# Performance work log

Hardware: AMD Instinct MI355X
Metric: run time of the kernel (lower is better)

Reference implementation:

```python
"""Hybrid diffusion / flow-matching backbone: one inference step (context pass + denoising step).

Trunk of DEPTH layers shared by both request groups. Every layer:
  x += 1/2 * gate1 * SwiGLU(mod(RMSNorm(x)))                      (macaron half FFN 1)
  x += gate2 * W_out[mixers(mod(RMSNorm(x)) @ W_in)]              (token mixing)
  x += 1/2 * gate3 * SwiGLU(mod(RMSNorm(x)))                      (macaron half FFN 2)
with mod(h) = h * (1 + scale) + shift, (shift, scale, gate) x 3 = SiLU(cond) @ ada_w[l] + ada_b[l].
Even layers: multi-scale pooling mixer (A, 4 channel groups) || bidirectional gated DeltaNet (B, 6 heads).
Odd layers:  chunked gMLP spatial gating (C, 6 head groups) || 2-D Fourier mixing (D, 4 channel groups).
Context tokens use cond = c_ctx and read only context; latent tokens use cond = c, carry a 2-D sin-cos
grid position embedding, and their DeltaNet scans (each direction) start from that direction's final
context state. All other mixers treat context and latent as separate sequences.

Inputs
  x_prompt    (BATCH, SEQ, D_MODEL)            context tokens of BATCH new requests
  x_sample    (DEC_BATCH, DEC_SEQ, D_MODEL)    noisy latent tokens (row = t // GRID_W, col = t % GRID_W)
  state_delta (DEC_BATCH, N_EVEN, 2, DN_HEADS, DN_DK, DN_DV)  cached final context scan states of the
              DeltaNet mixer of each even layer (axis 2: 0 = forward scan, 1 = backward scan), PAST_LEN ctx tokens
  c           (DEC_BATCH, D_MODEL)             conditioning vector of each denoising request
  c_ctx       (D_MODEL,)                       learned conditioning vector for context tokens
  weights     (see setup_inputs)
Outputs: tuple (y_prompt, y_sample, new_state_delta)
  y_prompt        (BATCH, SEQ, D_MODEL)
  y_sample        (DEC_BATCH, DEC_SEQ, D_MODEL)
  new_state_delta (BATCH, N_EVEN, 2, DN_HEADS, DN_DK, DN_DV)
"""
import math
import jax, jax.numpy as jnp
from jax import lax

D_MODEL = 1024
BATCH = 16
SEQ = 256
DEPTH = 4
DEC_BATCH = 2
DEC_SEQ = 1024

GRID_W = 64
EPS = 1e-6
D_FF = 2816
N_MOD = 9
N_EVEN = (DEPTH + 1) // 2
N_ODD = DEPTH // 2
POOL_SIZES = (2, 4, 8, 16)
POOL_GROUPS = 4
POOL_CH = 64
A_W = POOL_GROUPS * POOL_CH
DN_HEADS = 6
DN_DK = 128
DN_DV = 128
DN_CONV = 3
DN_CHUNK = 64
QK_W = DN_HEADS * DN_DK
B_W = DN_HEADS * DN_DV
CONV_CH = 2 * QK_W + B_W
P_EVEN = A_W + CONV_CH + B_W + 4 * DN_HEADS
O_EVEN = A_W + B_W
SGU_CHUNK = 128
SGU_HEADS = 6
SGU_CH = 128
C_W = SGU_HEADS * SGU_CH
FN_GROUPS = 4
FN_CH = 64
F_W = FN_GROUPS * FN_CH
P_ODD = 2 * C_W + F_W
O_ODD = C_W + F_W


F32 = jnp.float32


def _rms_norm(x, w):
    xf = x.astype(F32)
    y = xf * lax.rsqrt(jnp.mean(xf * xf, axis=-1, keepdims=True) + EPS)
    return (y * w.astype(F32)).astype(x.dtype)


def _modulate(h, shift, scale):
    return h * (1 + scale) + shift


def _swiglu(h, w_gate, w_up, w_down):
    return (jax.nn.silu(h @ w_gate) * (h @ w_up)) @ w_down


def _l2norm(x):
    return x * lax.rsqrt(jnp.sum(x * x, axis=-1, keepdims=True) + EPS)


def _grid_pos_embed(n_tok, dtype):
    rows = n_tok // GRID_W
    r = jnp.broadcast_to(jnp.arange(rows, dtype=F32)[:, None], (rows, GRID_W)).reshape(-1)
    col = jnp.broadcast_to(jnp.arange(GRID_W, dtype=F32)[None, :], (rows, GRID_W)).reshape(-1)
    quarter = D_MODEL // 4
    freq = jnp.exp(-math.log(10000.0) * jnp.arange(quarter, dtype=F32) / quarter)

    def emb(p):
        ang = p[:, None] * freq[None, :]
        return jnp.concatenate([jnp.sin(ang), jnp.cos(ang)], axis=-1)

    return jnp.concatenate([emb(r), emb(col)], axis=-1).astype(dtype)


def _pool_mixer(p, w, scale):
    bn, n, _ = p.shape
    pf = p.astype(F32).reshape(bn, n, POOL_GROUPS, POOL_CH)
    csum = jnp.concatenate([jnp.zeros_like(pf[:, :1]), jnp.cumsum(pf, axis=1)], axis=1)
    t = jnp.arange(n)
    outs = []
    for gi, size in enumerate(POOL_SIZES):
        lo = jnp.clip(t - size // 2, 0, n)
        hi = jnp.clip(t + size // 2, 0, n)
        cnt = (hi - lo).astype(F32)[None, :, None]
        cg = csum[:, :, gi]
        outs.append((cg[:, hi] - cg[:, lo]) / cnt - pf[:, :, gi])
    d = jnp.stack(outs, axis=2)
    y = jnp.einsum('blgc,gce->blge', d, w.astype(F32)).reshape(bn, n, A_W)
    return (y * scale.astype(F32)).astype(p.dtype)


def _short_conv(x, w):
    n = x.shape[1]
    pad = DN_CONV // 2
    xp = jnp.pad(x, ((0, 0), (pad, pad), (0, 0)))
    y = xp[:, 0:n] * w[0]
    for tap in range(1, DN_CONV):
        y = y + xp[:, tap:tap + n] * w[tap]
    return y


def _gated_delta_chunked(q, k, v, g, beta, s0):
    bn, n, nh, dk = q.shape
    dv = v.shape[-1]
    nc = n // DN_CHUNK
    cs = DN_CHUNK

    def chunks(t):
        t = t.reshape((bn, nc, cs, nh) + t.shape[3:])
        return jnp.moveaxis(t, 3, 1)

    q, k, v, g, beta = (chunks(t) for t in (q, k, v, g, beta))
    q = q * (dk ** -0.5)
    gc = jnp.cumsum(g, axis=-1)
    idx = jnp.arange(cs)
    lower = idx[:, None] >= idx[None, :]
    strict = idx[:, None] > idx[None, :]
    decay = jnp.exp(jnp.where(lower, gc[..., :, None] - gc[..., None, :], -jnp.inf))
    kb = k * beta[..., None]
    m = jnp.where(strict, jnp.einsum('bhnik,bhnjk->bhnij', kb, k) * decay, 0.0)
    eye = jnp.eye(cs, dtype=F32)
    tinv = lax.linalg.triangular_solve(eye + m, jnp.broadcast_to(eye, m.shape),
                                       left_side=True, lower=True)
    u = tinv @ (v * beta[..., None])
    w = tinv @ (kb * jnp.exp(gc)[..., None])
    a_intra = jnp.einsum('bhnik,bhnjk->bhnij', q, k) * decay
    q_dec = q * jnp.exp(gc)[..., None]
    k_dec = k * jnp.exp(gc[..., -1:] - gc)[..., None]
    g_last = jnp.exp(gc[..., -1])

    def step(s, inp):
        q_i, k_i, u_i, w_i, a_i, gl_i = inp
        v_new = u_i - w_i @ s
        o = q_i @ s + a_i @ v_new
        s = s * gl_i[..., None, None] + jnp.einsum('bhck,bhcv->bhkv', k_i, v_new)
        return s, o

    xs = tuple(jnp.moveaxis(t, 2, 0) for t in (q_dec, k_dec, u, w, a_intra, g_last))
    s_final, o = lax.scan(step, s0, xs)
    o = jnp.moveaxis(jnp.moveaxis(o, 0, 2), 1, 3).reshape(bn, n, nh, dv)
    return o, s_final


def _deltanet_mixer(qkv, z, b_f, b_b, a_f, a_b, conv_w, a_log, dt_bias, norm_w, s0):
    bn, n, _ = qkv.shape
    hq = jax.nn.silu(_short_conv(qkv.astype(F32), conv_w.astype(F32)))
    q, k, v = jnp.split(hq, [QK_W, 2 * QK_W], axis=-1)
    q = _l2norm(q.reshape(bn, n, DN_HEADS, DN_DK))
    k = _l2norm(k.reshape(bn, n, DN_HEADS, DN_DK))
    v = v.reshape(bn, n, DN_HEADS, DN_DV)
    a_log = a_log.astype(F32)
    dt_bias = dt_bias.astype(F32)
    s0 = s0.astype(F32)
    g_f = -jnp.exp(a_log[0]) * jax.nn.softplus(a_f.astype(F32) + dt_bias[0])
    g_b = -jnp.exp(a_log[1]) * jax.nn.softplus(a_b.astype(F32) + dt_bias[1])
    beta_f = jax.nn.sigmoid(b_f.astype(F32))
    beta_b = jax.nn.sigmoid(b_b.astype(F32))
    o_f, s_f = _gated_delta_chunked(q, k, v, g_f, beta_f, s0[:, 0])
    rev = lambda t: jnp.flip(t, axis=1)
    o_b, s_b = _gated_delta_chunked(rev(q), rev(k), rev(v), rev(g_b), rev(beta_b), s0[:, 1])
    o = o_f + rev(o_b)
    o = o * lax.rsqrt(jnp.mean(o * o, axis=-1, keepdims=True) + EPS) * norm_w.astype(F32)
    o = o * jax.nn.silu(z.astype(F32).reshape(bn, n, DN_HEADS, DN_DV))
    return o.reshape(bn, n, B_W).astype(qkv.dtype), jnp.stack([s_f, s_b], axis=1)


def _sgu_mixer(uv, norm_w, w_s, b_s):
    bn, n, _ = uv.shape
    u, v = jnp.split(jax.nn.gelu(uv), 2, axis=-1)
    vf = v.astype(F32)
    mu = jnp.mean(vf, axis=-1, keepdims=True)
    var = jnp.mean(jnp.square(vf - mu), axis=-1, keepdims=True)
    vn = (vf - mu) * lax.rsqrt(var + EPS) * norm_w.astype(F32)
    vn = vn.reshape(bn, n // SGU_CHUNK, SGU_CHUNK, SGU_HEADS, SGU_CH)
    mixed = jnp.einsum('hps,bnshc->bnphc', w_s.astype(F32), vn) + b_s.astype(F32).T[:, :, None]
    return u * mixed.reshape(bn, n, C_W).astype(u.dtype)


def _fourier_mixer(f, w):
    bn, n, _ = f.shape
    ff = f.astype(F32).reshape(bn, n, FN_GROUPS, FN_CH)
    spec = jnp.fft.fft2(ff, axes=(1, 3), norm='ortho').real
    y = jnp.einsum('blgc,gce->blge', spec, w.astype(F32)).reshape(bn, n, F_W)
    return y.astype(f.dtype)


def _trunk(x, cond, init_state, ffn1_norm, ffn1_w_gate, ffn1_w_up, ffn1_w_down, mix_norm,
           ffn2_norm, ffn2_w_gate, ffn2_w_up, ffn2_w_down, ada_w, ada_b, ev_w_in, ev_w_out,
           pool_w, pool_scale, dn_conv_w, dn_a_log, dn_dt_bias, dn_norm_w, od_w_in, od_w_out,
           sgu_norm, sgu_w, sgu_b, fnet_w, final_norm):
    ev_splits = [A_W, A_W + CONV_CH, A_W + CONV_CH + B_W, A_W + CONV_CH + B_W + DN_HEADS,
                 A_W + CONV_CH + B_W + 2 * DN_HEADS, A_W + CONV_CH + B_W + 3 * DN_HEADS]
    final_states = []
    for l in range(DEPTH):
        mod = (jax.nn.silu(cond) @ ada_w[l] + ada_b[l])[:, None, :]
        sh1, sc1, g1, sh2, sc2, g2, sh3, sc3, g3 = jnp.split(mod, N_MOD, axis=-1)
        h = _modulate(_rms_norm(x, ffn1_norm[l]), sh1, sc1)
        x = x + 0.5 * g1 * _swiglu(h, ffn1_w_gate[l], ffn1_w_up[l], ffn1_w_down[l])
        h = _modulate(_rms_norm(x, mix_norm[l]), sh2, sc2)
        if l % 2 == 0:
            e = l // 2
            p_a, qkv, z, b_f, b_b, a_f, a_b = jnp.split(h @ ev_w_in[e], ev_splits, axis=-1)
            y_a = _pool_mixer(p_a, pool_w[e], pool_scale[e])
            y_b, s_fin = _deltanet_mixer(qkv, z, b_f, b_b, a_f, a_b, dn_conv_w[e], dn_a_log[e],
                                         dn_dt_bias[e], dn_norm_w[e], init_state[:, e])
            final_states.append(s_fin)
            mix = jnp.concatenate([y_a, y_b], axis=-1) @ ev_w_out[e]
        else:
            j = l // 2
            uv, f = jnp.split(h @ od_w_in[j], [2 * C_W], axis=-1)
            y_c = _sgu_mixer(uv, sgu_norm[j], sgu_w[j], sgu_b[j])
            y_d = _fourier_mixer(f, fnet_w[j])
            mix = jnp.concatenate([y_c, y_d], axis=-1) @ od_w_out[j]
        x = x + g2 * mix
        h = _modulate(_rms_norm(x, ffn2_norm[l]), sh3, sc3)
        x = x + 0.5 * g3 * _swiglu(h, ffn2_w_gate[l], ffn2_w_up[l], ffn2_w_down[l])
    return _rms_norm(x, final_norm), jnp.stack(final_states, axis=1)


def setup_inputs(seed: int = 0) -> dict:
    key = jax.random.key(seed)
    ks = iter(jax.random.split(key, 40))

    def nrm(shape, scale):
        return jax.random.normal(next(ks), shape, F32) * scale

    def gain(shape):
        return 1.0 + 0.02 * jax.random.normal(next(ks), shape, F32)

    d = D_MODEL
    a_log = jnp.log(jax.random.uniform(next(ks), (N_EVEN, 2, DN_HEADS), F32, 1.0, 16.0))
    dt = jnp.exp(jax.random.uniform(next(ks), (N_EVEN, 2, DN_HEADS), F32)
                 * (math.log(0.1) - math.log(0.001)) + math.log(0.001))
    dt_bias = dt + jnp.log(-jnp.expm1(-dt))
    return {
        'x_prompt': nrm((BATCH, SEQ, d), 1.0),
        'x_sample': nrm((DEC_BATCH, DEC_SEQ, d), 1.0),
        'state_delta': nrm((DEC_BATCH, N_EVEN, 2, DN_HEADS, DN_DK, DN_DV), DN_DK ** -0.5),
        'c': nrm((DEC_BATCH, d), 1.0),
        'c_ctx': nrm((d,), 1.0),
        'ffn1_norm': gain((DEPTH, d)),
        'ffn1_w_gate': nrm((DEPTH, d, D_FF), d ** -0.5),
        'ffn1_w_up': nrm((DEPTH, d, D_FF), d ** -0.5),
        'ffn1_w_down': nrm((DEPTH, D_FF, d), D_FF ** -0.5),
        'mix_norm': gain((DEPTH, d)),
        'ffn2_norm': gain((DEPTH, d)),
        'ffn2_w_gate': nrm((DEPTH, d, D_FF), d ** -0.5),
        'ffn2_w_up': nrm((DEPTH, d, D_FF), d ** -0.5),
        'ffn2_w_down': nrm((DEPTH, D_FF, d), D_FF ** -0.5),
        'ada_w': nrm((DEPTH, d, N_MOD * d), 0.5 * d ** -0.5),
        'ada_b': nrm((DEPTH, N_MOD * d), 0.02),
        'ev_w_in': nrm((N_EVEN, d, P_EVEN), d ** -0.5),
        'ev_w_out': nrm((N_EVEN, O_EVEN, d), O_EVEN ** -0.5),
        'pool_w': nrm((N_EVEN, POOL_GROUPS, POOL_CH, POOL_CH), POOL_CH ** -0.5),
        'pool_scale': gain((N_EVEN, A_W)),
        'dn_conv_w': nrm((N_EVEN, DN_CONV, CONV_CH), DN_CONV ** -0.5),
        'dn_a_log': a_log,
        'dn_dt_bias': dt_bias,
        'dn_norm_w': gain((N_EVEN, DN_DV)),
        'od_w_in': nrm((N_ODD, d, P_ODD), d ** -0.5),
        'od_w_out': nrm((N_ODD, O_ODD, d), O_ODD ** -0.5),
        'sgu_norm': gain((N_ODD, C_W)),
        'sgu_w': nrm((N_ODD, SGU_HEADS, SGU_CHUNK, SGU_CHUNK), SGU_CHUNK ** -0.5),
        'sgu_b': nrm((N_ODD, SGU_HEADS, SGU_CHUNK), 0.02),
        'fnet_w': nrm((N_ODD, FN_GROUPS, FN_CH, FN_CH), FN_CH ** -0.5),
        'final_norm': gain((d,)),
    }


def reference(x_prompt, x_sample, state_delta, c, c_ctx, ffn1_norm, ffn1_w_gate, ffn1_w_up,
              ffn1_w_down, mix_norm, ffn2_norm, ffn2_w_gate, ffn2_w_up, ffn2_w_down, ada_w, ada_b,
              ev_w_in, ev_w_out, pool_w, pool_scale, dn_conv_w, dn_a_log, dn_dt_bias, dn_norm_w,
              od_w_in, od_w_out, sgu_norm, sgu_w, sgu_b, fnet_w, final_norm):
    weights = (ffn1_norm, ffn1_w_gate, ffn1_w_up, ffn1_w_down, mix_norm, ffn2_norm, ffn2_w_gate,
               ffn2_w_up, ffn2_w_down, ada_w, ada_b, ev_w_in, ev_w_out, pool_w, pool_scale,
               dn_conv_w, dn_a_log, dn_dt_bias, dn_norm_w, od_w_in, od_w_out, sgu_norm, sgu_w,
               sgu_b, fnet_w, final_norm)
    zero_state = jnp.zeros((x_prompt.shape[0], N_EVEN, 2, DN_HEADS, DN_DK, DN_DV), F32)
    y_prompt, new_state_delta = _trunk(x_prompt, c_ctx[None, :], zero_state, *weights)
    x_lat = x_sample + _grid_pos_embed(x_sample.shape[1], x_sample.dtype)[None]
    y_sample, _ = _trunk(x_lat, c, state_delta, *weights)
    return (y_prompt, y_sample, new_state_delta)
```

## Files before the change

### kernel.hip

```cpp
#include <hip/hip_runtime.h>
#include <cstdio>
#include <cstdint>

#ifndef ONE_LAUNCH
#define ONE_LAUNCH 1
#endif

#define GAS __attribute__((address_space(1)))
#define LAS __attribute__((address_space(3)))
#define CAS __attribute__((address_space(4)))
typedef unsigned short bf16;
typedef float f32x4 __attribute__((ext_vector_type(4)));
typedef float f32x2 __attribute__((ext_vector_type(2)));
typedef short bf16x8 __attribute__((ext_vector_type(8)));
typedef unsigned u32x4 __attribute__((ext_vector_type(4)));
typedef unsigned u32x2 __attribute__((ext_vector_type(2)));

constexpr int D = 1024, NCTX = 4096, NLAT = 2048, M = 6144, FF = 2816, DEPTH = 4;
constexpr int CTX_B = 16, CTX_L = 256, LAT_B = 2, LAT_L = 1024;
constexpr int NUP = 2 * FF;
constexpr int P_EVEN = 3352, P_EVEN_PAD = 3584, P_ODD = 1792;
constexpr int LDP = 3584;
constexpr int NH = 6, DK = 128;
constexpr float EPS = 1e-6f;
constexpr int NSEQ = CTX_B + LAT_B;

constexpr size_t MiB = 1u << 20;
constexpr size_t WS_CTL = 0, CTL_BYTES = 1 * MiB;
constexpr size_t WS_MOD = 1 * MiB;
constexpr size_t WS_WUP = 2 * MiB, WUP_SZ = 11 * MiB;
constexpr size_t WS_WDN = 90 * MiB, WDN_SZ = 5632 * 1024;
constexpr size_t WS_EVIN = 134 * MiB, EVIN_SZ = 7 * MiB;
constexpr size_t WS_EVOUT = 148 * MiB, SQ_SZ = 2 * MiB;
constexpr size_t WS_ODIN = 152 * MiB, ODIN_SZ = 4 * MiB;
constexpr size_t WS_ODOUT = 160 * MiB;
constexpr size_t WS_X = 164 * MiB;
constexpr size_t WS_HN = 188 * MiB;
constexpr size_t WS_HH = 200 * MiB;
constexpr size_t WS_P = 233 * MiB;
constexpr size_t WS_Y = 317 * MiB;
constexpr size_t WS_QN = 329 * MiB, WS_KN = 347 * MiB, WS_VV = 365 * MiB, WS_OF = 383 * MiB, WS_OB = 401 * MiB;
constexpr size_t WS_AG = 419 * MiB, WS_BT = 420 * MiB;
constexpr size_t WS_ZR = 421 * MiB, WS_ZI = 427 * MiB, WS_SPEC = 433 * MiB;
constexpr size_t WS_DW = 439 * MiB, WS_DQ = 457 * MiB, WS_DAI = 475 * MiB, WS_DKT = 484 * MiB, WS_DUT = 502 * MiB, WS_DGL = 520 * MiB;
constexpr size_t WS_BIAS = 521 * MiB;
constexpr size_t WS_END = 522 * MiB;

constexpr size_t CTL_ST_OFF = 262144;
constexpr size_t CTL_SS_OFF = 524288;
constexpr int NBMAX = 5632;
constexpr size_t WS_SGUW = 1 * MiB + 512 * 1024;
constexpr int CW_GXCC = 8192;
constexpr int CW_GCNT = 16384;
constexpr int CW_BAR = 4096;

constexpr int LDS_MAIN = 160768;
constexpr int LDS_MISC = LDS_MAIN;
constexpr int LDS_BYTES = LDS_MAIN + 1024;

__device__ __forceinline__ float wave_sum(float v) {
#pragma unroll
    for (int o = 1; o < 64; o <<= 1) v += __shfl_xor(v, o);
    return v;
}
typedef __bf16 bf16x2_t __attribute__((ext_vector_type(2)));
__device__ __forceinline__ unsigned pk2(float lo, float hi) { const f32x2 v = {lo, hi}; const bf16x2_t b = __builtin_convertvector(v, bf16x2_t); return __builtin_bit_cast(unsigned, b); }
__device__ __forceinline__ unsigned f2bf(float f) { return pk2(f, 0.f) & 0xffffu; }
__device__ __forceinline__ float rcp_f(float x) { return __builtin_amdgcn_rcpf(x); }
__device__ __forceinline__ float rsq_f(float x) { return __builtin_amdgcn_rsqf(x); }
__device__ __forceinline__ float silu_f(float x) { return x * rcp_f(1.f + __expf(-x)); }
__device__ __forceinline__ float sigmoid_f(float x) { return rcp_f(1.f + __expf(-x)); }
__device__ __forceinline__ float gelu_tanh(float x) { const float u2 = 1.5957691216057308f * (x + 0.044715f * x * x * x); return x * rcp_f(1.f + __expf(-u2)); }
__device__ __forceinline__ float softplus_f(float x) { return x > 20.f ? x : log1pf(expf(x)); }
__device__ __forceinline__ int cond_of_row(int r) { return r < NCTX ? 0 : (r < NCTX + LAT_L ? 1 : 2); }
__device__ __forceinline__ void seq_of_row(int r, int& s0, int& L) { if (r < NCTX) { s0 = r & ~(CTX_L - 1); L = CTX_L; } else { s0 = NCTX + ((r - NCTX) & ~(LAT_L - 1)); L = LAT_L; } }

#define XB_TMO      128
#define XB_XCNT(j)  (256  + 64 * (j))
#define XB_XSUB(j)  (1280 + 64 * (j))
#define XB_XGEN(j)  (2304 + 64 * (j))
#define XB_TOP      3328
#define XB_TOPGEN   3392
#define XCD_BAR_WORDS 3456
#define XB_SPIN_CAP (1u << 18)
__device__ __forceinline__ unsigned xb_ld(unsigned* p)              { return __hip_atomic_load(p, __ATOMIC_RELAXED, __HIP_MEMORY_SCOPE_AGENT); }
__device__ __forceinline__ unsigned xb_add(unsigned* p, unsigned v) { return __hip_atomic_fetch_add(p, v, __ATOMIC_RELAXED, __HIP_MEMORY_SCOPE_AGENT); }
__device__ __forceinline__ unsigned xb_xcc_id() { return (unsigned)__builtin_amdgcn_s_getreg((3 << 11) | 20) & 0xFu; }
#define XB_SPIN(cond, bar) do { unsigned _sp = 0; while (cond) { __builtin_amdgcn_s_sleep(1); \
    if ((++_sp & 255u) == 0u) { if (xb_ld(&(bar)[XB_TMO])) break; if (_sp > XB_SPIN_CAP) { atomicAdd(&(bar)[XB_TMO], 1u); break; } } } } while (0)
struct XcdBarrier { unsigned* bar; unsigned x; volatile LAS unsigned* st; };
__device__ __forceinline__ XcdBarrier xcd_barrier_post(unsigned* bar, volatile LAS unsigned* st) {
    XcdBarrier b; b.bar = bar; b.x = xb_xcc_id(); b.st = st;
    if (threadIdx.x == 0) (void)xb_add(&bar[XB_XCNT(b.x)], 1u);
    return b;
}
__device__ __forceinline__ void xcd_barrier_complete(unsigned* bar, unsigned x, unsigned& nloc, unsigned& nx) {
    const unsigned G = gridDim.x * gridDim.y * gridDim.z;
    unsigned sum, cnt, mine, sp = 0u;
    for (;;) {
        sum = 0u; cnt = 0u; mine = 0u;
#pragma unroll
        for (unsigned j = 0; j < 16; ++j) { const unsigned c = xb_ld(&bar[XB_XCNT(j)]); sum += c; cnt += (c > 0u) ? 1u : 0u; mine = (j == x) ? c : mine; }
        if (sum == G) break;
        __builtin_amdgcn_s_sleep(1);
        if ((++sp & 255u) == 0u) { if (xb_ld(&bar[XB_TMO])) break; if (sp > XB_SPIN_CAP) { atomicAdd(&bar[XB_TMO], 1u); break; } }
    }
    nloc = mine > 0u ? mine : 1u; nx = cnt > 0u ? cnt : 1u;
}
__device__ __forceinline__ void xcd_barrier(const XcdBarrier& b) {
    asm volatile("s_waitcnt vmcnt(0)" ::: "memory");
    __syncthreads();
    if (threadIdx.x == 0) {
        unsigned* bar = b.bar;
        __builtin_amdgcn_s_waitcnt(0);
        unsigned nloc = b.st[0], nx = b.st[1];
        if (nloc == 0u) { xcd_barrier_complete(bar, b.x, nloc, nx); b.st[0] = nloc; b.st[1] = nx; }
        const unsigned old = xb_add(&bar[XB_XSUB(b.x)], 1u);
        const unsigned gen = old / nloc;
        if (old + 1u == (gen + 1u) * nloc) {
            __builtin_amdgcn_fence(__ATOMIC_RELEASE, "agent");
            asm volatile("s_waitcnt vmcnt(0)" ::: "memory");
            const unsigned og = xb_add(&bar[XB_TOP], 1u);
            const unsigned tg = og / nx;
            if (og + 1u == (tg + 1u) * nx) xb_add(&bar[XB_TOPGEN], 1u);
            else XB_SPIN(xb_ld(&bar[XB_TOPGEN]) == tg, bar);
            __builtin_amdgcn_fence(__ATOMIC_ACQUIRE, "agent");
            xb_add(&bar[XB_XGEN(b.x)], 1u);
            asm volatile("s_waitcnt vmcnt(0)" ::: "memory");
        } else {
            XB_SPIN(xb_ld(&bar[XB_XGEN(b.x)]) == gen, bar);
            __builtin_amdgcn_fence(__ATOMIC_ACQUIRE, "agent");
            asm volatile("s_waitcnt vmcnt(0)" ::: "memory");
        }
    }
    __syncthreads();
}

__device__ __forceinline__ void group_barrier(unsigned* ctl, int group) {
    asm volatile("s_waitcnt vmcnt(0)" ::: "memory");
    __syncthreads();
    if (threadIdx.x == 0) {
        unsigned* cnt = ctl + CW_GCNT + 64 * group;
        __builtin_amdgcn_s_waitcnt(0);
        const unsigned old = xb_add(cnt, 1u), target = (old / 8u + 1u) * 8u;
        unsigned sp = 0;
        while (xb_ld(cnt) < target) { __builtin_amdgcn_s_sleep(1); if (++sp > (1u << 22)) break; }
        __builtin_amdgcn_fence(__ATOMIC_ACQUIRE, "agent");
        asm volatile("s_waitcnt vmcnt(0)" ::: "memory");
    }
    __syncthreads();
}
struct Args { const float* in[31]; float* out; unsigned char* ws; int ph_lo, ph_hi; };
enum { I_XP = 0, I_XS, I_STATE, I_C, I_CCTX, I_F1N, I_F1G, I_F1U, I_F1D, I_MIXN, I_F2N, I_F2G, I_F2U, I_F2D, I_ADAW, I_ADAB, I_EVIN, I_EVOUT,
       I_POOLW, I_POOLS, I_CONVW, I_ALOG, I_DTB, I_DNNW, I_ODIN, I_ODOUT, I_SGUN, I_SGUW, I_SGUB, I_FNETW, I_FINN };

struct Frame {
    LAS unsigned char* lds;
    int tid, lane, wave, vcu, G;
    bool grp;
    const CAS Args* a;
};

#define DS_READ128(dst, addr) asm volatile("ds_read_b128 %0, %1" : "=v"(dst) : "v"((unsigned)(addr)))
__device__ __forceinline__ void lgkm_wait(int n) {
    switch (n) { case 0: asm volatile("s_waitcnt lgkmcnt(0)" ::: "memory"); break; case 1: asm volatile("s_waitcnt lgkmcnt(1)" ::: "memory"); break;
                 case 2: asm volatile("s_waitcnt lgkmcnt(2)" ::: "memory"); break; case 3: asm volatile("s_waitcnt lgkmcnt(3)" ::: "memory"); break;
                 case 4: asm volatile("s_waitcnt lgkmcnt(4)" ::: "memory"); break; case 5: asm volatile("s_waitcnt lgkmcnt(5)" ::: "memory"); break;
                 case 6: asm volatile("s_waitcnt lgkmcnt(6)" ::: "memory"); break; default: asm volatile("s_waitcnt lgkmcnt(7)" ::: "memory"); break; }
}
__device__ __forceinline__ void vm_wait(int n) {
    switch (n) { case 0: asm volatile("s_waitcnt vmcnt(0)" ::: "memory"); break; case 4: asm volatile("s_waitcnt vmcnt(4)" ::: "memory"); break;
                 case 5: asm volatile("s_waitcnt vmcnt(5)" ::: "memory"); break; case 6: asm volatile("s_waitcnt vmcnt(6)" ::: "memory"); break;
                 case 7: asm volatile("s_waitcnt vmcnt(7)" ::: "memory"); break; case 8: asm volatile("s_waitcnt vmcnt(8)" ::: "memory"); break;
                 case 9: asm volatile("s_waitcnt vmcnt(9)" ::: "memory"); break; default: asm volatile("s_waitcnt vmcnt(0)" ::: "memory"); break; }
}
template <int NFRAG, class Epi>
__device__ __forceinline__ void gemm_tile(LAS unsigned char* lds, const int tid, const bf16* A, const bf16* Bt, int K, int row0, int col0, const Epi& E) {
    constexpr int BN = 32 * NFRAG, NPB = BN / 8, A_BYTES = 192 * 128, B_BYTES = BN * 128, STAGE = A_BYTES + B_BYTES, NBI = (NPB + 7) / 8;
    constexpr int NS = (3 * STAGE <= LDS_MAIN) ? 3 : 2;
    static_assert(NS * STAGE <= LDS_MAIN, "LDS");
    const int lane = tid & 63, wid = __builtin_amdgcn_readfirstlane(tid >> 6), wm = wid >> 1, wn = wid & 1, fr = lane & 15, fq = lane >> 4;
    const int r = lane >> 3, slot = lane & 7;
    const int srow = wid * 8 + r;
    const int chunk = slot ^ ((srow >> 1) & 7);
    const char* gA = (const char*)(A + (size_t)(row0 + srow) * K) + chunk * 16;
    const char* gB = (const char*)(Bt + (size_t)(col0 + srow) * K) + chunk * 16;
    const size_t pstep = (size_t)64 * K * 2;
    const int nt = K / 64;
    const int nbw = (NPB - wid + 7) / 8;
    const unsigned ldsb = (unsigned)(uintptr_t)lds;
    const int rowA0 = wm * 48 + fr, rowB0 = wn * NFRAG * 16 + fr;
    int offA[2], offB[2];
#pragma unroll
    for (int kk = 0; kk < 2; ++kk) {
        offA[kk] = rowA0 * 128 + (((kk * 4 + fq) ^ ((rowA0 >> 1) & 7)) << 4);
        offB[kk] = A_BYTES + rowB0 * 128 + (((kk * 4 + fq) ^ ((rowB0 >> 1) & 7)) << 4);
    }
    f32x4 acc[3][NFRAG];
#pragma unroll
    for (int i = 0; i < 3; ++i)
#pragma unroll
        for (int j = 0; j < NFRAG; ++j) acc[i][j] = (f32x4){0.f, 0.f, 0.f, 0.f};
    typename Epi::template Hold<NFRAG> hold;
    E.template preload<NFRAG>(hold, row0 + wm * 48 + fr, col0 + wn * NFRAG * 16 + fq * 4, tid, row0, col0);

#define GEMM_STAGE(buf, t) do { LAS unsigned char* sA_ = lds + (buf) * STAGE + wid * 1024; \
        _Pragma("unroll") for (int i_ = 0; i_ < 3; ++i_) \
            __builtin_amdgcn_global_load_lds((const unsigned*)(gA + i_ * pstep + (size_t)(t) * 128), (LAS unsigned*)(sA_ + i_ * 8192), 16, 0, 0); \
        _Pragma("unroll") for (int i_ = 0; i_ < NBI; ++i_) if (wid + 8 * i_ < NPB) \
            __builtin_amdgcn_global_load_lds((const unsigned*)(gB + i_ * pstep + (size_t)(t) * 128), (LAS unsigned*)(sA_ + A_BYTES + i_ * 8192), 16, 0, 0); } while (0)

    GEMM_STAGE(0, 0);
    if (NS == 3) GEMM_STAGE(1, 1);
    int sbuf = 0;
    for (int t = 0; t < nt; ++t) {
        if (NS == 3) {
            if (t + 1 < nt) { if (nbw == NBI) vm_wait(3 + NBI); else vm_wait(3 + NBI - 1); } else vm_wait(0);
            __builtin_amdgcn_s_barrier();
            if (t + 2 < nt) { const int nb_ = (sbuf >= 1) ? sbuf - 1 : 2; GEMM_STAGE(nb_, t + 2); }
        } else {
            asm volatile("s_waitcnt vmcnt(0)" ::: "memory");
            __syncthreads();
            if (t + 1 < nt) GEMM_STAGE((t + 1) & 1, t + 1);
        }
        {
            const unsigned sbo = (unsigned)sbuf * STAGE;
            const unsigned aA0 = ldsb + sbo + offA[0], aA1 = ldsb + sbo + offA[1], aB0 = ldsb + sbo + offB[0], aB1 = ldsb + sbo + offB[1];
            bf16x8 af[2][3], bq[4];
#pragma unroll
            for (int mf = 0; mf < 3; ++mf) { DS_READ128(af[0][mf], aA0 + mf * 2048); }
#pragma unroll
            for (int mf = 0; mf < 3; ++mf) { DS_READ128(af[1][mf], aA1 + mf * 2048); }
            constexpr int TOT = 2 * NFRAG;
#pragma unroll
            for (int f = 0; f < 3; ++f) { DS_READ128(bq[f], aB0 + f * 2048); }
#pragma unroll
            for (int f = 0; f < TOT; ++f) {
                if (f + 3 < TOT) { const int g = f + 3; DS_READ128(bq[g & 3], ((g >= NFRAG) ? aB1 + (g - NFRAG) * 2048 : aB0 + g * 2048)); }
                const int outstanding = (f + 3 < TOT) ? 3 : (TOT - 1 - f);
                lgkm_wait(outstanding);
                asm volatile("" : "+v"(bq[f & 3]));
                __builtin_amdgcn_sched_barrier(0);
                const int kk = (f >= NFRAG) ? 1 : 0, nf = f - kk * NFRAG;
#pragma unroll
                for (int mf = 0; mf < 3; ++mf) acc[mf][nf] = __builtin_amdgcn_mfma_f32_16x16x32_bf16(bq[f & 3], af[kk][mf], acc[mf][nf], 0, 0, 0);
            }
        }
        sbuf = (sbuf + 1 == NS) ? 0 : sbuf + 1;
    }
#undef GEMM_STAGE
    __syncthreads();
    E.template stage<NFRAG>(hold, (LAS float*)lds, tid);
    __syncthreads();
    E.template operator()<NFRAG>(acc, hold, row0 + wm * 48 + fr, col0 + wn * NFRAG * 16 + fq * 4, fq, (const LAS float*)lds, wm * 48 + fr, wn * NFRAG * 16 + fq * 4);
    asm volatile("s_waitcnt vmcnt(0)" ::: "memory");
    __syncthreads();
}

template <int RB, int PITCH>
__device__ __forceinline__ void image_store(const LAS unsigned char* img, unsigned char* dst, size_t ldb, int lane) {
    constexpr int CPR = RB / 16, TOT = 48 * CPR;
#pragma unroll
    for (int j = 0; j < (TOT + 63) / 64; ++j) {
        const int ci = lane + 64 * j;
        if (ci < TOT) { const int r = ci / CPR, ch = ci - r * CPR; *(u32x4*)(dst + (size_t)r * ldb + ch * 16) = *(const LAS u32x4*)(img + r * PITCH + ch * 16); }
    }
}
struct Pre { const float* ss; const float* bias; };
struct PreHold { float rs, b[3]; };
__device__ __forceinline__ void pre_fetch(const Pre& p, PreHold& h, int tid, int row0, int col0, int BN) {
    h.rs = (tid < 192) ? p.ss[row0 + tid] : 0.f;
#pragma unroll
    for (int q = 0; q < 3; ++q) { const int i = tid + 512 * q; const int c = i / BN, j = i - c * BN; h.b[q] = (i < 3 * BN) ? p.bias[c * NBMAX + col0 + j] : 0.f; }
}
__device__ __forceinline__ void pre_write(const PreHold& h, LAS float* sc, int tid, int BN) {
    if (tid < 192) sc[tid] = rsq_f(h.rs * (1.f / D) + EPS);
#pragma unroll
    for (int q = 0; q < 3; ++q) { const int i = tid + 512 * q; if (i < 3 * BN) sc[256 + i] = h.b[q]; }
}
struct EpiUp {
    bf16* H; Pre pre;
    template <int NFRAG> struct Hold { PreHold ph; };
    template <int NFRAG> __device__ __forceinline__ void preload(Hold<NFRAG>& h, int, int, int tid, int row0, int col0) const { pre_fetch(pre, h.ph, tid, row0, col0, 32 * NFRAG); }
    template <int NFRAG> __device__ __forceinline__ void stage(const Hold<NFRAG>& h, LAS float* sc, int tid) const { pre_write(h.ph, sc, tid, 32 * NFRAG); }
    template <int NFRAG> __device__ __forceinline__ void operator()(f32x4 (&acc)[3][NFRAG], const Hold<NFRAG>&, int row, int colq, int fq, const LAS float* sc, int lrow, int lcol) const {
        constexpr int RB = 16 * NFRAG;
        const int wm = lrow / 48, wn = lcol / (16 * NFRAG), fr = lrow - wm * 48;
        LAS unsigned char* img = (LAS unsigned char*)sc + 8192 + (wm * 2 + wn) * (48 * RB);
#pragma unroll
        for (int mf = 0; mf < 3; ++mf) {
            const int rr = row + mf * 16; const float rs = sc[lrow + mf * 16];
            const LAS float* bp = sc + 256 + cond_of_row(rr) * (32 * NFRAG) + lcol;
#pragma unroll
            for (int nf = 0; nf < NFRAG; ++nf) {
                const f32x4 v = acc[mf][nf] * rs + *(const LAS f32x4*)(bp + nf * 16);
                *(LAS unsigned*)(img + (mf * 16 + fr) * RB + nf * 16 + fq * 4) = pk2(silu_f(v[0]) * v[2], silu_f(v[1]) * v[3]);
            }
        }
        const int lane = fq * 16 + fr;
        bf16* hb = H + (size_t)(row - fr) * FF + ((colq - fq * 4) >> 1);
#pragma unroll
        for (int j = 0; j < (48 * NFRAG + 63) / 64; ++j) {
            const int ci = lane + 64 * j;
            if (ci < 48 * NFRAG) { const int r = ci / NFRAG, ch = ci - r * NFRAG; *(u32x4*)(hb + (size_t)r * FF + ch * 8) = *(const LAS u32x4*)(img + r * RB + ch * 16); }
        }
    }
};
struct EpiRes {
    float* X; const float* mod; int layer, gidx; float scale;
    bf16* XS; float* ssn; const float* nwn; int ln, wn;
    template <int NFRAG> struct Hold { f32x4 xv[3][NFRAG]; float g, c; };
    template <int NFRAG> __device__ __forceinline__ void preload(Hold<NFRAG>& h, int row, int colq, int tid, int, int col0) const {
        constexpr int BN = 32 * NFRAG; static_assert(3 * BN <= 512, "one vector element per thread");
#pragma unroll
        for (int mf = 0; mf < 3; ++mf)
#pragma unroll
            for (int nf = 0; nf < NFRAG; ++nf) h.xv[mf][nf] = *(const f32x4*)(X + (size_t)(row + mf * 16) * D + colq + nf * 16);
        const int c = tid / BN, j = tid - c * BN; h.g = 0.f; h.c = 0.f;
        if (tid < 3 * BN) {
            h.g = mod[((size_t)(layer * 3 + c) * 9 + gidx) * 1024 + col0 + j] * scale;
            h.c = nwn[col0 + j] * (mod[((size_t)(ln * 3 + c) * 9 + wn * 3 + 1) * 1024 + col0 + j] + 1.0f);
        }
    }
    template <int NFRAG> __device__ __forceinline__ void stage(const Hold<NFRAG>& h, LAS float* sc, int tid) const {
        constexpr int BN = 32 * NFRAG;
        if (tid < 3 * BN) { sc[256 + tid] = h.g; sc[256 + 3 * BN + tid] = h.c; }
    }
    template <int NFRAG> __device__ __forceinline__ void operator()(f32x4 (&acc)[3][NFRAG], const Hold<NFRAG>& h, int row, int colq, int fq, const LAS float* sc, int lrow, int lcol) const {
        constexpr int BN = 32 * NFRAG, RBX = 64 * NFRAG, RBS = 32 * NFRAG, PX = RBX + 16, PS = RBS + 16;
        const int wm = lrow / 48, wn = lcol / (16 * NFRAG), fr = lrow - wm * 48, lane = fq * 16 + fr;
        LAS unsigned char* imx = (LAS unsigned char*)sc + 8192 + (wm * 2 + wn) * (48 * PX);
        u32x2 hsw[3][NFRAG];
#pragma unroll
        for (int mf = 0; mf < 3; ++mf) {
            const int rr = row + mf * 16, cnd = cond_of_row(rr);
            const LAS float* gp = sc + 256 + cnd * BN + lcol; const LAS float* cp = sc + 256 + 3 * BN + cnd * BN + lcol;
            float ssq = 0.f;
#pragma unroll
            for (int nf = 0; nf < NFRAG; ++nf) {
                const f32x4 x = h.xv[mf][nf] + acc[mf][nf] * *(const LAS f32x4*)(gp + nf * 16);
                *(LAS f32x4*)(imx + (mf * 16 + fr) * PX + nf * 64 + fq * 16) = x;
                if (ssn) {
                    const f32x4 hs = x * *(const LAS f32x4*)(cp + nf * 16);
                    hsw[mf][nf].x = pk2(hs[0], hs[1]); hsw[mf][nf].y = pk2(hs[2], hs[3]);
                    ssq += (x[0] * x[0] + x[1] * x[1]) + (x[2] * x[2] + x[3] * x[3]);
                }
            }
            if (ssn) { ssq += __shfl_xor(ssq, 16); ssq += __shfl_xor(ssq, 32); if (fq == 0) atomicAdd(ssn + rr, ssq); }
        }
        const size_t o0 = (size_t)(row - fr) * D + (colq - fq * 4);
        image_store<RBX, PX>(imx, (unsigned char*)(X + o0), (size_t)D * 4, lane);
        if (ssn) {
#pragma unroll
            for (int mf = 0; mf < 3; ++mf)
#pragma unroll
                for (int nf = 0; nf < NFRAG; ++nf) *(LAS u32x2*)(imx + (mf * 16 + fr) * PS + nf * 32 + fq * 8) = hsw[mf][nf];
            image_store<RBS, PS>(imx, (unsigned char*)(XS + o0), (size_t)D * 2, lane);
        }
    }
};
struct EpiStore {
    bf16* P; float* GT; Pre pre;
    template <int NFRAG> struct Hold { PreHold ph; };
    template <int NFRAG> __device__ __forceinline__ void preload(Hold<NFRAG>& h, int, int, int tid, int row0, int col0) const { pre_fetch(pre, h.ph, tid, row0, col0, 32 * NFRAG); }
    template <int NFRAG> __device__ __forceinline__ void stage(const Hold<NFRAG>& h, LAS float* sc, int tid) const { pre_write(h.ph, sc, tid, 32 * NFRAG); }
    template <int NFRAG> __device__ __forceinline__ void operator()(f32x4 (&acc)[3][NFRAG], const Hold<NFRAG>&, int row, int colq, int fq, const LAS float* sc, int lrow, int lcol) const {
        constexpr int RB = 32 * NFRAG, PB = RB + 16;
        const int wm = lrow / 48, wn = lcol / (16 * NFRAG), fr = lrow - wm * 48, lane = fq * 16 + fr;
        LAS unsigned char* img = (LAS unsigned char*)sc + 8192 + (wm * 2 + wn) * (48 * PB);
#pragma unroll
        for (int mf = 0; mf < 3; ++mf) {
            const int rr = row + mf * 16; const float rs = sc[lrow + mf * 16];
            const LAS float* bp = sc + 256 + cond_of_row(rr) * (32 * NFRAG) + lcol;
#pragma unroll
            for (int nf = 0; nf < NFRAG; ++nf) {
                const f32x4 v = acc[mf][nf] * rs + *(const LAS f32x4*)(bp + nf * 16);
                const int c = colq + nf * 16;
                u32x2 w; w.x = pk2(v[0], v[1]); w.y = pk2(v[2], v[3]);
                *(LAS u32x2*)(img + (mf * 16 + fr) * PB + nf * 32 + fq * 8) = w;
                if (c >= 3328 && c < 3352) *(f32x4*)(GT + (size_t)rr * 24 + (c - 3328)) = v;
            }
        }
        image_store<RB, PB>(img, (unsigned char*)(P + (size_t)(row - fr) * LDP + (colq - fq * 4)), (size_t)LDP * 2, lane);
    }
};

template <int NFRAG, class Epi>
__device__ __forceinline__ void gemm_phase(Frame& F, const bf16* A, const bf16* Bt, int K, int N, const Epi& E) {
    constexpr int BN = 32 * NFRAG;
    const int NT = N / BN, nitems = 32 * NT;
    for (int i = F.vcu; i < nitems; i += F.G) {
        const int panel = (i >> 3) & 31, ct = (i & 7) + 8 * (i >> 8);
        gemm_tile<NFRAG, Epi>(F.lds, F.tid, A, Bt, K, panel * 192, ct * BN, E);
    }
}

__device__ __forceinline__ void transpose_item(const float* W, int K, int N, int ldw, bf16* WT, int mode, LAS float* scr, int item, int lane, const float* shp, float* biasp) {
    const int nblk = (N + 63) / 64, kb = item / nblk, nb = item % nblk, k0 = 64 * kb, n0 = 64 * nb;
    const int lc = (lane & 15) * 4, lr = lane >> 4;
    f32x4 v[16];
#pragma unroll
    for (int i = 0; i < 16; ++i) v[i] = (n0 + lc < N) ? __builtin_nontemporal_load((const f32x4*)(W + (size_t)(k0 + 4 * i + lr) * ldw + n0 + lc)) : (f32x4){0.f, 0.f, 0.f, 0.f};
    float sh0 = 0.f, sh1 = 0.f, sh2 = 0.f;
    if (biasp) { sh0 = shp[k0 + lane]; sh1 = shp[9216 + k0 + lane]; sh2 = shp[2 * 9216 + k0 + lane]; }
#pragma unroll
    for (int i = 0; i < 16; ++i) { LAS float* p = scr + (4 * i + lr) * 65 + lc; p[0] = v[i][0]; p[1] = v[i][1]; p[2] = v[i][2]; p[3] = v[i][3]; }
    asm volatile("s_waitcnt lgkmcnt(0)" ::: "memory");
    const int c = lane & 7;
#pragma unroll
    for (int j = 0; j < 8; ++j) {
        const int nl = (lane >> 3) + 8 * j, n = n0 + nl; const LAS float* s = scr + (8 * c) * 65 + nl;
        u32x4 o; o.x = pk2(s[0 * 65], s[1 * 65]); o.y = pk2(s[2 * 65], s[3 * 65]); o.z = pk2(s[4 * 65], s[5 * 65]); o.w = pk2(s[6 * 65], s[7 * 65]);
        const int dr = (mode == 0) ? n : ((n >> 1) * 4 + (n & 1) + (mode == 2 ? 2 : 0));
        if (n < N) *(u32x4*)(WT + (size_t)dr * K + k0 + 8 * c) = o;
    }
    if (biasp) {
        float b0 = 0.f, b1 = 0.f, b2 = 0.f;
#pragma unroll
        for (int kk = 0; kk < 64; ++kk) {
            const float w = scr[kk * 65 + lane];
            b0 += w * __builtin_bit_cast(float, __builtin_amdgcn_readlane(__builtin_bit_cast(int, sh0), kk));
            b1 += w * __builtin_bit_cast(float, __builtin_amdgcn_readlane(__builtin_bit_cast(int, sh1), kk));
            b2 += w * __builtin_bit_cast(float, __builtin_amdgcn_readlane(__builtin_bit_cast(int, sh2), kk));
        }
        const int n = n0 + lane, dr = (mode == 0) ? n : ((n >> 1) * 4 + (n & 1) + (mode == 2 ? 2 : 0));
        if (n < N) { atomicAdd(biasp + dr, b0); atomicAdd(biasp + NBMAX + dr, b1); atomicAdd(biasp + 2 * NBMAX + dr, b2); }
    }
    asm volatile("s_waitcnt lgkmcnt(0)" ::: "memory");
}

__device__ __forceinline__ void phase_setup(Frame& F) {
    const CAS Args& a = *F.a;
    unsigned char* ws = a.ws;
    {
        LAS float* sc = (LAS float*)F.lds;
        LAS float* red = sc + 3 * 1024;
        for (int i = F.tid; i < 3 * 1024; i += 512) { const int c = i >> 10, k = i & 1023; const float v = (c == 0) ? a.in[I_CCTX][k] : a.in[I_C][(c - 1) * 1024 + k]; sc[i] = silu_f(v); }
        __syncthreads();
        float* mod = (float*)(ws + WS_MOD);
        for (int it = F.vcu; it < 4 * 288; it += F.G) {
            const int l = it / 288, r_ = it % 288, kr = r_ / 36, seg = r_ % 36;
            const int k0 = kr * 128 + F.wave * 16;
            const float* W = a.in[I_ADAW] + (size_t)l * 1024 * 9216 + (size_t)k0 * 9216 + seg * 256 + F.lane * 4;
            f32x4 w[16];
#pragma unroll
            for (int k = 0; k < 16; ++k) w[k] = __builtin_nontemporal_load((const f32x4*)(W + (size_t)k * 9216));
            f32x4 s0 = {0, 0, 0, 0}, s1 = s0, s2 = s0;
#pragma unroll
            for (int k = 0; k < 16; ++k) { s0 += w[k] * sc[k0 + k]; s1 += w[k] * sc[1024 + k0 + k]; s2 += w[k] * sc[2048 + k0 + k]; }
            LAS float* rp = red + (F.wave * 64 + F.lane) * 12;
#pragma unroll
            for (int j = 0; j < 4; ++j) { rp[j] = s0[j]; rp[4 + j] = s1[j]; rp[8 + j] = s2[j]; }
            __syncthreads();
            if (F.tid < 256) {
                const int ln = F.tid >> 2, j = F.tid & 3, n = seg * 256 + F.tid;
#pragma unroll
                for (int c = 0; c < 3; ++c) {
                    float s = 0.f;
#pragma unroll
                    for (int wv = 0; wv < 8; ++wv) s += red[(wv * 64 + ln) * 12 + c * 4 + j];
                    if (kr == 0) s += a.in[I_ADAB][l * 9216 + n];
                    atomicAdd(mod + (size_t)(l * 3 + c) * 9216 + n, s);
                }
            }
            __syncthreads();
        }
        __syncthreads();
    }
    {
        const int gw = F.vcu * 8 + F.wave, NGW = F.G * 8;
        for (int it = gw; it < 2 * NH * 16384 / 512; it += NGW) {
            const float* sp = a.in[I_SGUW] + (size_t)it * 512 + F.lane * 8;
            const f32x4 x0 = *(const f32x4*)sp, x1 = *(const f32x4*)(sp + 4);
            u32x4 o; o.x = pk2(x0[0], x0[1]); o.y = pk2(x0[2], x0[3]); o.z = pk2(x1[0], x1[1]); o.w = pk2(x1[2], x1[3]);
            *(u32x4*)((bf16*)(ws + WS_SGUW) + (size_t)it * 512 + F.lane * 8) = o;
        }
        __syncthreads();
    }
    {
        const int gw = F.vcu * 8 + F.wave, NGW = F.G * 8;
        for (int it = gw; it < 2 * (P_EVEN_PAD - P_EVEN); it += NGW) {
            const int e = it / (P_EVEN_PAD - P_EVEN), rr = P_EVEN + it % (P_EVEN_PAD - P_EVEN);
            u32x4* p = (u32x4*)((bf16*)(ws + WS_EVIN + (size_t)e * EVIN_SZ) + (size_t)rr * D);
            p[F.lane] = (u32x4){0, 0, 0, 0}; p[64 + F.lane] = (u32x4){0, 0, 0, 0};
        }
        float* X = (float*)(ws + WS_X);
        for (int row = gw; row < M; row += NGW) {
            float* xo = X + (size_t)row * D;
            if (row < NCTX) {
                const f32x4* src = (const f32x4*)(a.in[I_XP] + (size_t)row * D);
#pragma unroll
                for (int j = 0; j < 4; ++j) ((f32x4*)xo)[j * 64 + F.lane] = src[j * 64 + F.lane];
            } else {
                const int t = (row - NCTX) & (LAT_L - 1); const float pr = (float)(t >> 6), pc = (float)(t & 63);
                const float* src = a.in[I_XS] + (size_t)(row - NCTX) * D;
#pragma unroll
                for (int j = 0; j < 16; ++j) {
                    const int ch = j * 64 + F.lane, seg = ch >> 8, i = ch & 255;
                    const float freq = expf(-9.210340371976184f * (float)i * (1.0f / 256.0f));
                    const float ang = ((seg < 2) ? pr : pc) * freq;
                    const float pe = (seg & 1) ? cosf(ang) : sinf(ang);
                    xo[ch] = src[ch] + pe;
                }
            }
        }
    }
}

__device__ __forceinline__ const bf16* sub_weight(unsigned char* ws, int s, int& N) {
    const int l = s / 3, which = s % 3, e = l >> 1;
    if (which != 1) { N = NUP; return (const bf16*)(ws + WS_WUP + (size_t)(l * 2 + (which == 2 ? 1 : 0)) * WUP_SZ); }
    if ((l & 1) == 0) { N = P_EVEN_PAD; return (const bf16*)(ws + WS_EVIN + (size_t)e * EVIN_SZ); }
    N = 2048; return (const bf16*)(ws + WS_ODIN + (size_t)e * ODIN_SZ);
}
__device__ __forceinline__ void phase_init(Frame& F) {
    const CAS Args& a = *F.a; unsigned char* ws = a.ws;
    const float* mod = (const float*)(ws + WS_MOD);
    const int gw = F.vcu * 8 + F.wave, NGW = F.G * 8;
    {
        LAS float* T = (LAS float*)F.lds;
        LAS float* wt = T + 64 * 128;
        LAS float* tw = wt + 64 * 65;
        if (F.tid < 64) { tw[F.tid] = cospif((float)F.tid * (1.f / 32.f)); tw[64 + F.tid] = sinpif((float)F.tid * (1.f / 32.f)); }
        __syncthreads();
        for (int it = F.vcu; it < 2 * 4 * 16; it += F.G) {
            const int j = it >> 6, g = (it >> 4) & 3, k0 = (it & 15) * 64;
            const float* Wg = a.in[I_FNETW] + ((size_t)j * 4 + g) * 4096;
            {
                const int c = F.tid >> 3, eb = (F.tid & 7) * 8;
                float ac[8], as[8];
#pragma unroll
                for (int q = 0; q < 8; ++q) { ac[q] = 0.f; as[q] = 0.f; }
                for (int m = 0; m < 64; ++m) {
                    const int idx = (m * c) & 63; const float cs = tw[idx], sn = tw[64 + idx];
                    const f32x4 w0 = *(const f32x4*)(Wg + m * 64 + eb), w1 = *(const f32x4*)(Wg + m * 64 + eb + 4);
#pragma unroll
                    for (int q = 0; q < 4; ++q) { ac[q] += cs * w0[q]; ac[4 + q] += cs * w1[q]; as[q] -= sn * w0[q]; as[4 + q] -= sn * w1[q]; }
                }
#pragma unroll
                for (int q = 0; q < 8; ++q) { T[c * 128 + eb + q] = ac[q] * 0.125f; T[c * 128 + 64 + eb + q] = as[q] * 0.125f; }
                const int kk = F.tid >> 3, c8 = (F.tid & 7) * 8;
                const float* wp = a.in[I_ODIN] + (size_t)j * D * P_ODD + (size_t)(k0 + kk) * P_ODD + 1536 + g * 64 + c8;
                const f32x4 x0 = *(const f32x4*)wp, x1 = *(const f32x4*)(wp + 4);
#pragma unroll
                for (int q = 0; q < 4; ++q) { wt[kk * 65 + c8 + q] = x0[q]; wt[kk * 65 + c8 + 4 + q] = x1[q]; }
            }
            __syncthreads();
            {
                const int col = F.tid & 127, kq = F.tid >> 7;
                float acc[16];
#pragma unroll
                for (int q = 0; q < 16; ++q) acc[q] = 0.f;
                for (int c = 0; c < 64; ++c) {
                    const float t = T[c * 128 + col];
#pragma unroll
                    for (int q = 0; q < 16; ++q) acc[q] += wt[(kq * 16 + q) * 65 + c] * t;
                }
                const int drow = 1536 + ((col < 64) ? (g * 64 + col) : (256 + g * 64 + col - 64));
                bf16* dst = (bf16*)(ws + WS_ODIN + (size_t)j * ODIN_SZ) + (size_t)drow * D + k0 + kq * 16;
                u32x4 o0, o1;
                o0.x = pk2(acc[0], acc[1]); o0.y = pk2(acc[2], acc[3]); o0.z = pk2(acc[4], acc[5]); o0.w = pk2(acc[6], acc[7]);
                o1.x = pk2(acc[8], acc[9]); o1.y = pk2(acc[10], acc[11]); o1.z = pk2(acc[12], acc[13]); o1.w = pk2(acc[14], acc[15]);
                *(u32x4*)dst = o0; *(u32x4*)(dst + 8) = o1;
                const float* shp = (const float*)(ws + WS_MOD) + ((size_t)((2 * j + 1) * 3) * 9 + 3) * 1024 + k0 + kq * 16 + (F.lane & 15);
                const float s0v = shp[0], s1v = shp[9216], s2v = shp[2 * 9216];
                float b0 = 0.f, b1 = 0.f, b2 = 0.f;
#pragma unroll
                for (int q = 0; q < 16; ++q) {
                    b0 += acc[q] * __builtin_bit_cast(float, __builtin_amdgcn_readlane(__builtin_bit_cast(int, s0v), q));
                    b1 += acc[q] * __builtin_bit_cast(float, __builtin_amdgcn_readlane(__builtin_bit_cast(int, s1v), q));
                    b2 += acc[q] * __builtin_bit_cast(float, __builtin_amdgcn_readlane(__builtin_bit_cast(int, s2v), q));
                }
                float* bp = (float*)(ws + WS_BIAS) + (size_t)(3 * (2 * j + 1) + 1) * 3 * NBMAX + drow;
                atomicAdd(bp, b0); atomicAdd(bp + NBMAX, b1); atomicAdd(bp + 2 * NBMAX, b2);
            }
            __syncthreads();
        }
    }
    {
        LAS float* scr = (LAS float*)(F.lds + F.wave * 16640);
        const int gw = F.vcu * 8 + F.wave, NGW = F.G * 8;
        constexpr int IT_G = 16 * 44, IT_D = 44 * 16, IT_EVIN = 16 * 53, IT_SQ = 16 * 16, IT_ODIN = 16 * 24;
        static_assert(IT_G == IT_D, "decode");
        constexpr int PER_FFN = 2 * IT_G + IT_D;
        constexpr int TOT = 8 * PER_FFN + 2 * (IT_EVIN + IT_SQ + IT_ODIN + IT_SQ);
        for (int it = gw; it < TOT; it += NGW) {
            int r = it; const float* W; bf16* WT; int K, N, mode, ldw = 0, sub_s = -1;
            if (r < 8 * PER_FFN) {
                const int f = r / PER_FFN, l = f >> 1, s = f & 1; r -= f * PER_FFN;
                const int sub = r / IT_G; r -= sub * IT_G;
                const int idx = (sub == 0) ? (s ? I_F2G : I_F1G) : ((sub == 1) ? (s ? I_F2U : I_F1U) : (s ? I_F2D : I_F1D));
                W = a.in[idx] + (size_t)l * D * FF;
                WT = (sub == 2) ? (bf16*)(ws + WS_WDN + (size_t)f * WDN_SZ) : (bf16*)(ws + WS_WUP + (size_t)f * WUP_SZ);
                K = (sub == 2) ? FF : D; N = (sub == 2) ? D : FF; mode = (sub == 2) ? 0 : sub + 1;
                if (sub != 2) sub_s = 3 * l + (s ? 2 : 0);
            } else {
                r -= 8 * PER_FFN;
                constexpr int PER_E = IT_EVIN + IT_SQ + IT_ODIN + IT_SQ;
                const int e = r / PER_E; r -= e * PER_E;
                K = D; mode = 0;
                if (r < IT_EVIN) { W = a.in[I_EVIN] + (size_t)e * D * P_EVEN; N = P_EVEN; WT = (bf16*)(ws + WS_EVIN + (size_t)e * EVIN_SZ); sub_s = 3 * (2 * e) + 1; }
                else if (r < IT_EVIN + IT_SQ) { r -= IT_EVIN; W = a.in[I_EVOUT] + (size_t)e * D * D; N = D; WT = (bf16*)(ws + WS_EVOUT + (size_t)e * SQ_SZ); }
                else if (r < IT_EVIN + IT_SQ + IT_ODIN) { r -= IT_EVIN + IT_SQ; W = a.in[I_ODIN] + (size_t)e * D * P_ODD; N = 1536; ldw = P_ODD; WT = (bf16*)(ws + WS_ODIN + (size_t)e * ODIN_SZ); sub_s = 3 * (2 * e + 1) + 1; }
                else { r -= IT_EVIN + IT_SQ + IT_ODIN; W = a.in[I_ODOUT] + (size_t)e * D * D; N = D; WT = (bf16*)(ws + WS_ODOUT + (size_t)e * SQ_SZ); }
            }
            const float* shp = nullptr; float* biasp = nullptr;
            if (sub_s >= 0) { shp = (const float*)(ws + WS_MOD) + ((size_t)((sub_s / 3) * 3) * 9 + (sub_s % 3) * 3) * 1024; biasp = (float*)(ws + WS_BIAS) + (size_t)sub_s * 3 * NBMAX; }
            transpose_item(W, K, N, ldw ? ldw : N, WT, mode, scr, r, F.lane, shp, biasp);
        }
    }
    {
        const float* X = (const float*)(ws + WS_X); bf16* XS = (bf16*)(ws + WS_HN);
        float* ss = (float*)(ws + WS_CTL + CTL_SS_OFF);
        const float* nw = a.in[I_F1N];
        for (int row = gw; row < M; row += NGW) {
            const f32x4* xr = (const f32x4*)(X + (size_t)row * D) + F.lane;
            f32x4 v[4]; float s = 0.f;
#pragma unroll
            for (int j = 0; j < 4; ++j) { v[j] = xr[64 * j]; s += v[j][0] * v[j][0] + v[j][1] * v[j][1] + v[j][2] * v[j][2] + v[j][3] * v[j][3]; }
            s = wave_sum(s);
            if (F.lane == 0) ss[row] = s;
            const float* mb = mod + ((size_t)(0 * 3 + cond_of_row(row)) * 9 + 1) * 1024;
            u32x2* o = (u32x2*)(XS + (size_t)row * D) + F.lane;
#pragma unroll
            for (int j = 0; j < 4; ++j) {
                const int k = (64 * j + F.lane) * 4;
                const f32x4 h = v[j] * *(const f32x4*)(nw + k) * (*(const f32x4*)(mb + k) + 1.0f);
                u32x2 pkd; pkd.x = pk2(h[0], h[1]); pkd.y = pk2(h[2], h[3]);
                o[64 * j] = pkd;
            }
        }
    }
}

__device__ __forceinline__ void phase_final(Frame& F, bool panel_local) {
    const CAS Args& a = *F.a;
    const float* X = (const float*)(a.ws + WS_X);
    const float* nw = a.in[I_FINN];
    const int gw = panel_local ? (F.vcu & 7) * 8 + F.wave : F.vcu * 8 + F.wave, NGW = panel_local ? 64 : F.G * 8;
    const int rbeg = panel_local ? (F.vcu >> 3) * 192 : 0, rend = panel_local ? rbeg + 192 : M;
    for (int row = rbeg + gw; row < rend; row += NGW) {
        const f32x4* xr = (const f32x4*)(X + (size_t)row * D) + F.lane;
        f32x4 v[4]; float s = 0.f;
#pragma unroll
        for (int j = 0; j < 4; ++j) { v[j] = xr[64 * j]; s += v[j][0] * v[j][0] + v[j][1] * v[j][1] + v[j][2] * v[j][2] + v[j][3] * v[j][3]; }
        const float rstd = 1.0f / sqrtf(wave_sum(s) * (1.f / D) + EPS);
        f32x4* o = (f32x4*)(a.out + (size_t)row * D) + F.lane;
#pragma unroll
        for (int j = 0; j < 4; ++j) { const f32x4 w = *(const f32x4*)(nw + (64 * j + F.lane) * 4); o[64 * j] = v[j] * rstd * w; }
    }
}

__device__ __forceinline__ float wave_matvec64(float d, const float* W, int lane) {
    float y = 0.f;
#pragma unroll
    for (int c = 0; c < 64; ++c) { const float dc = __builtin_bit_cast(float, __builtin_amdgcn_readlane(__builtin_bit_cast(int, d), c)); y += dc * W[c * 64 + lane]; }
    return y;
}

__device__ __forceinline__ int perm32(int x) { return (x & ~31) | ((x & 12) << 1) | ((x & 16) >> 2) | (x & 3); }
__device__ __forceinline__ int sw256(int row, int c16) { return row * 256 + ((c16 ^ (row & 15)) << 4); }
__device__ __forceinline__ int sw128(int row, int c8) { return row * 128 + ((c8 ^ ((row >> 1) & 7)) << 4); }
__device__ __forceinline__ int e128(int row, int col) { return sw128(row, col >> 3) + (col & 7) * 2; }
__device__ __forceinline__ void dn_item_decode(int cc, int& row0, int& L, int& c) {
    if (cc < 64) { row0 = (cc >> 2) * CTX_L; L = CTX_L; c = cc & 3; } else { const int q = cc - 64; row0 = NCTX + (q >> 4) * LAT_L; L = LAT_L; c = q & 15; }
}
#define MFMA16(a, b, c) __builtin_amdgcn_mfma_f32_16x16x32_bf16((a), (b), (c), 0, 0, 0)

__device__ __forceinline__ void phase_dn_prep(Frame& F, int e) {
    const CAS Args& a = *F.a;
    const bf16* P = (const bf16*)(a.ws + WS_P); const float* GT = (const float*)(a.ws + WS_AG);
    const float* cw = a.in[I_CONVW] + (size_t)e * 3 * 2304;
    LAS unsigned char* L = F.lds;
    constexpr int CWL = 114688;
    constexpr int KB = 0, QB = 16384, VBT = 32768, KGT = 49152, KDT = 65536, AIo = 81920, MM = 90112, TT = 98304, TN = 106496, MD = 114688, XT = 118784, SM = 139264, VB16 = 140288;
    LAS float* sm = (LAS float*)(L + SM);
    const int wave = F.wave;
    for (int rec = F.vcu; rec < 1152; rec += F.G) {
        int tid_ = F.tid; asm volatile("" : "+v"(tid_));
        const int lane = tid_ & 63, fr = lane & 15, fq = lane >> 4;
        const int dir = rec & 1, h = (rec >> 1) % NH, cc = rec / (2 * NH);
        int row0, Ls, c; dn_item_decode(cc, row0, Ls, c);
        __syncthreads();
        for (int i_ = tid_; i_ < 1152; i_ += 512) { const int part = i_ / 384, r_ = i_ % 384, tap = r_ >> 7, ch = r_ & 127; ((LAS float*)(L + CWL))[i_] = cw[tap * 2304 + part * 768 + h * 128 + ch]; }
        if (wave == 0) {
            const int row = row0 + (dir ? (Ls - 1 - (c * 64 + lane)) : (c * 64 + lane));
            const float araw = GT[(size_t)row * 24 + 12 + dir * 6 + h], braw = GT[(size_t)row * 24 + dir * 6 + h];
            const float al = a.in[I_ALOG][(e * 2 + dir) * 6 + h], dtb = a.in[I_DTB][(e * 2 + dir) * 6 + h];
            float x = -expf(al) * softplus_f(araw + dtb); const float b = sigmoid_f(braw);
#pragma unroll
            for (int o = 1; o < 64; o <<= 1) { const float t = __shfl_up(x, o); if (lane >= o) x += t; }
            const float gl = __shfl(x, 63);
            sm[lane] = x; sm[64 + lane] = b; sm[128 + lane] = expf(x); sm[192 + lane] = expf(gl - x);
            if (lane == 63) ((float*)(a.ws + WS_DGL))[rec] = expf(x);
        }
        __syncthreads();
        {
            const int i = tid_ >> 3, cg = tid_ & 7;
            const int row = row0 + (dir ? (Ls - 1 - (c * 64 + i)) : (c * 64 + i));
            const int tl = row - row0; const bool hp = tl > 0, hn = tl < Ls - 1;
            float kf[16], qf[16], vf[16];
#pragma unroll
            for (int part = 0; part < 3; ++part) {
                const int pc = 256 + part * 768 + h * 128 + cg * 16;
                const bf16* p1 = P + (size_t)row * LDP + pc;
                const LAS float* wl = (const LAS float*)(L + CWL) + part * 384 + cg * 16;
                float out[16];
#pragma unroll
                for (int q8 = 0; q8 < 2; ++q8) {
                    const u32x4 r1 = *(const u32x4*)(p1 + q8 * 8);
                    const u32x4 r0 = hp ? *(const u32x4*)(p1 - LDP + q8 * 8) : (u32x4){0, 0, 0, 0};
                    const u32x4 r2 = hn ? *(const u32x4*)(p1 + LDP + q8 * 8) : (u32x4){0, 0, 0, 0};
                    const unsigned a0[4] = {r0.x, r0.y, r0.z, r0.w}, a1[4] = {r1.x, r1.y, r1.z, r1.w}, a2[4] = {r2.x, r2.y, r2.z, r2.w};
#pragma unroll
                    for (int d = 0; d < 4; ++d) {
#pragma unroll
                        for (int hh = 0; hh < 2; ++hh) {
                            const int j = q8 * 8 + d * 2 + hh;
                            const float x0 = __builtin_bit_cast(float, hh ? (a0[d] & 0xffff0000u) : (a0[d] << 16));
                            const float x1 = __builtin_bit_cast(float, hh ? (a1[d] & 0xffff0000u) : (a1[d] << 16));
                            const float x2 = __builtin_bit_cast(float, hh ? (a2[d] & 0xffff0000u) : (a2[d] << 16));
                            out[j] = silu_f(x0 * wl[j] + x1 * wl[128 + j] + x2 * wl[256 + j]);
                        }
                    }
                }
                if (part < 2) {
                    float ssq = 0.f;
#pragma unroll
                    for (int j = 0; j < 16; ++j) ssq += out[j] * out[j];
                    ssq += __shfl_xor(ssq, 1); ssq += __shfl_xor(ssq, 2); ssq += __shfl_xor(ssq, 4);
                    const float rs = rsq_f(ssq + EPS) * (part == 0 ? 0.08838834764831845f : 1.0f);
#pragma unroll
                    for (int j = 0; j < 16; ++j) { if (part == 0) qf[j] = out[j] * rs; else kf[j] = out[j] * rs; }
                } else {
#pragma unroll
                    for (int j = 0; j < 16; ++j) vf[j] = out[j];
                }
            }
            const float eg = sm[128 + i];
#pragma unroll
            for (int hf = 0; hf < 2; ++hf) {
                u32x4 kk, qq, vv;
                kk.x = pk2(kf[hf * 8 + 0], kf[hf * 8 + 1]); kk.y = pk2(kf[hf * 8 + 2], kf[hf * 8 + 3]); kk.z = pk2(kf[hf * 8 + 4], kf[hf * 8 + 5]); kk.w = pk2(kf[hf * 8 + 6], kf[hf * 8 + 7]);
                qq.x = pk2(qf[hf * 8 + 0], qf[hf * 8 + 1]); qq.y = pk2(qf[hf * 8 + 2], qf[hf * 8 + 3]); qq.z = pk2(qf[hf * 8 + 4], qf[hf * 8 + 5]); qq.w = pk2(qf[hf * 8 + 6], qf[hf * 8 + 7]);
                vv.x = pk2(vf[hf * 8 + 0], vf[hf * 8 + 1]); vv.y = pk2(vf[hf * 8 + 2], vf[hf * 8 + 3]); vv.z = pk2(vf[hf * 8 + 4], vf[hf * 8 + 5]); vv.w = pk2(vf[hf * 8 + 6], vf[hf * 8 + 7]);
                *(LAS u32x4*)(L + KB + sw256(i, cg * 2 + hf)) = kk;
                *(LAS u32x4*)(L + QB + sw256(i, cg * 2 + hf)) = qq;
                *(LAS u32x4*)(L + VB16 + sw256(i, cg * 2 + hf)) = vv;
            }
            bf16* QD = (bf16*)(a.ws + WS_DQ) + (size_t)rec * 8192 + i * 128;
#pragma unroll
            for (int qq = 0; qq < 4; ++qq) {
                const int pos = perm32(cg * 16 + 4 * qq);
                u32x2 w; w.x = pk2(qf[4 * qq] * eg, qf[4 * qq + 1] * eg); w.y = pk2(qf[4 * qq + 2] * eg, qf[4 * qq + 3] * eg);
                *(u32x2*)(QD + pos) = w;
            }
        }
        __syncthreads();
        {
            const int kdl = lane & 15, ipl = lane >> 4;
#pragma unroll 2
            for (int it8 = 0; it8 < 8; ++it8) {
                const int combo = wave * 8 + it8, kd = (combo & 7) * 16 + kdl, i0 = 2 * ((combo >> 3) * 4 + ipl);
                const int a0 = sw256(i0, kd >> 3) + (kd & 7) * 2, a1 = sw256(i0 + 1, kd >> 3) + (kd & 7) * 2;
                const float k0 = __builtin_bit_cast(float, (unsigned)(*(const LAS bf16*)(L + KB + a0)) << 16), k1 = __builtin_bit_cast(float, (unsigned)(*(const LAS bf16*)(L + KB + a1)) << 16);
                const float v0 = __builtin_bit_cast(float, (unsigned)(*(const LAS bf16*)(L + VB16 + a0)) << 16), v1 = __builtin_bit_cast(float, (unsigned)(*(const LAS bf16*)(L + VB16 + a1)) << 16);
                const float be0 = sm[64 + i0], be1 = sm[65 + i0], eg0 = sm[128 + i0], eg1 = sm[129 + i0], ek0 = sm[192 + i0], ek1 = sm[193 + i0];
                *(LAS unsigned*)(L + VBT + e128(kd, i0)) = pk2(v0 * be0, v1 * be1);
                *(LAS unsigned*)(L + KGT + e128(kd, i0)) = pk2(k0 * be0 * eg0, k1 * be1 * eg1);
                *(LAS unsigned*)(L + KDT + e128(kd, perm32(i0))) = pk2(k0 * ek0, k1 * ek1);
            }
        }
        __syncthreads();
        const int mi = wave >> 1;
#pragma unroll
        for (int f = 0; f < 2; ++f) {
            const int nj = (wave & 1) * 2 + f;
            f32x4 kkacc = {0.f, 0.f, 0.f, 0.f}, qkacc = {0.f, 0.f, 0.f, 0.f};
            if (nj <= mi) {
#pragma unroll
                for (int ks = 0; ks < 4; ++ks) {
                    const bf16x8 ak = *(const LAS bf16x8*)(L + KB + sw256(mi * 16 + fr, ks * 4 + fq));
                    const bf16x8 aq = *(const LAS bf16x8*)(L + QB + sw256(mi * 16 + fr, ks * 4 + fq));
                    const bf16x8 bk = *(const LAS bf16x8*)(L + KB + sw256(nj * 16 + fr, ks * 4 + fq));
                    kkacc = MFMA16(ak, bk, kkacc); qkacc = MFMA16(aq, bk, qkacc);
                }
            }
            const int j = nj * 16 + fr, i0 = mi * 16 + 4 * fq; const float gcj = sm[j];
#pragma unroll
            for (int r = 0; r < 4; ++r) {
                const int i = i0 + r; const float dec = (i >= j) ? __expf(sm[i] - gcj) : 0.f;
                const float mv = (i > j) ? (sm[64 + i] * kkacc[r] * dec) : 0.f;
                if (nj <= mi) *(LAS bf16*)(L + MM + e128(i, j)) = (bf16)f2bf(mv);
                if (nj == mi) *(LAS float*)(L + MD + ((mi * 16 + 4 * fq + r) * 16 + fr) * 4) = mv;
                if (nj > mi) *(LAS bf16*)(L + TN + e128(i, j)) = (bf16)0;
                *(LAS bf16*)(L + AIo + e128(i, perm32(j))) = (bf16)f2bf(qkacc[r] * dec);
            }
        }
        __syncthreads();
        if (wave == 0) {
            const int b = lane >> 4, cc_ = lane & 15;
            const LAS float* md = (const LAS float*)(L + MD) + b * 256;
            float T[16];
#pragma unroll
            for (int i = 0; i < 16; ++i) {
                float s = (i == cc_) ? 1.f : 0.f;
#pragma unroll
                for (int jj = 0; jj < i; ++jj) s -= md[i * 16 + jj] * T[jj];
                T[i] = s;
            }
#pragma unroll
            for (int i = 0; i < 16; ++i) *(LAS bf16*)(L + TN + e128(16 * b + i, 16 * b + cc_)) = (bf16)f2bf(T[i]);
#pragma unroll
            for (int hf = 0; hf < 2; ++hf) {
                u32x4 t; t.x = pk2(T[hf * 8 + 0], T[hf * 8 + 1]); t.y = pk2(T[hf * 8 + 2], T[hf * 8 + 3]); t.z = pk2(T[hf * 8 + 4], T[hf * 8 + 5]); t.w = pk2(T[hf * 8 + 6], T[hf * 8 + 7]);
                *(LAS u32x4*)(L + TT + sw128(16 * b + cc_, 2 * b + hf)) = t;
            }
        }
        __syncthreads();
#pragma unroll
        for (int lvl = 1; lvl <= 3; ++lvl) {
            if (wave < 4 - lvl) {
                const int J = wave, I = wave + lvl;
                f32x4 x = {0.f, 0.f, 0.f, 0.f};
                const bf16x8 zero8 = {0, 0, 0, 0, 0, 0, 0, 0};
#pragma unroll
                for (int ks = 0; ks < (lvl == 3 ? 2 : 1); ++ks) {
                    const bf16x8 am = *(const LAS bf16x8*)(L + MM + sw128(16 * I + fr, 2 * J + 4 * ks + fq));
                    bf16x8 bt = *(const LAS bf16x8*)(L + TT + sw128(16 * J + fr, 2 * J + 4 * ks + fq));
                    if (4 * ks + fq >= 2 * lvl) bt = zero8;
                    x = MFMA16(am, bt, x);
                }
                LAS unsigned char* xt = L + XT + wave * 512;
                { u32x2 t; t.x = pk2(x[0], x[1]); t.y = pk2(x[2], x[3]); *(LAS u32x2*)(xt + fr * 32 + fq * 8) = t; }
                const bf16x8 ad = *(const LAS bf16x8*)(L + TN + sw128(16 * I + fr, 2 * I + (fq & 1)));
                bf16x8 bx = *(const LAS bf16x8*)(xt + fr * 32 + (fq & 1) * 16);
                if (fq >= 2) bx = zero8;
                f32x4 t4 = {0.f, 0.f, 0.f, 0.f};
                t4 = MFMA16(ad, bx, t4);
#pragma unroll
                for (int r = 0; r < 4; ++r) *(LAS bf16*)(L + TN + e128(16 * I + 4 * fq + r, 16 * J + fr)) = (bf16)f2bf(-t4[r]);
                { u32x2 t; t.x = pk2(-t4[0], -t4[1]); t.y = pk2(-t4[2], -t4[3]); *(LAS u32x2*)(L + TT + e128(16 * J + fr, 16 * I + 4 * fq)) = t; }
            }
            __syncthreads();
        }
        {
            bf16* UT = (bf16*)(a.ws + WS_DUT) + (size_t)rec * 8192;
            bf16* Wn = (bf16*)(a.ws + WS_DW) + (size_t)rec * 8192;
            const int ui = wave & 3;
#pragma unroll
            for (int f = 0; f < 4; ++f) {
                const int dvf = (wave >> 2) * 4 + f;
                f32x4 acc = {0.f, 0.f, 0.f, 0.f};
#pragma unroll
                for (int ks = 0; ks < 2; ++ks) {
                    const bf16x8 ta = *(const LAS bf16x8*)(L + TN + sw128(ui * 16 + fr, ks * 4 + fq));
                    const bf16x8 vb = *(const LAS bf16x8*)(L + VBT + sw128(dvf * 16 + fr, ks * 4 + fq));
                    acc = MFMA16(ta, vb, acc);
                }
                u32x2 t; t.x = pk2(acc[0], acc[1]); t.y = pk2(acc[2], acc[3]);
                *(u32x2*)(UT + (dvf * 16 + fr) * 64 + ui * 16 + 4 * fq) = t;
            }
#pragma unroll
            for (int f = 0; f < 4; ++f) {
                f32x4 acc = {0.f, 0.f, 0.f, 0.f};
#pragma unroll
                for (int ks = 0; ks < 2; ++ks) {
                    const bf16x8 ka = *(const LAS bf16x8*)(L + KGT + sw128(wave * 16 + fr, ks * 4 + fq));
                    const bf16x8 tb = *(const LAS bf16x8*)(L + TN + sw128(f * 16 + fr, ks * 4 + fq));
                    acc = MFMA16(ka, tb, acc);
                }
                u32x2 t; t.x = pk2(-acc[0], -acc[1]); t.y = pk2(-acc[2], -acc[3]);
                *(u32x2*)(Wn + (f * 16 + fr) * 128 + perm32(wave * 16 + 4 * fq)) = t;
            }
            {
                const int rw = tid_ >> 3, c8 = tid_ & 7;
                *(u32x4*)((unsigned char*)(a.ws + WS_DAI) + (size_t)rec * 8192 + rw * 128 + c8 * 16) = *(const LAS u32x4*)(L + AIo + sw128(rw, c8));
#pragma unroll
                for (int k2 = 0; k2 < 2; ++k2) {
                    const int rr = rw + 64 * k2;
                    *(u32x4*)((unsigned char*)(a.ws + WS_DKT) + (size_t)rec * 16384 + rr * 128 + c8 * 16) = *(const LAS u32x4*)(L + KDT + sw128(rr, c8));
                }
            }
        }
    }
    __syncthreads();
}

__device__ __forceinline__ void phase_dn_scan(Frame& F, int e) {
    const CAS Args& a = *F.a;
    LAS unsigned char* L = F.lds;
    constexpr int BUF = 57344, oW = 0, oQ = 16384, oA = 32768, oK = 40960;
    const int wave = F.wave;
    const unsigned char* gW = (const unsigned char*)(a.ws + WS_DW); const unsigned char* gQ = (const unsigned char*)(a.ws + WS_DQ);
    const unsigned char* gA = (const unsigned char*)(a.ws + WS_DAI); const unsigned char* gK = (const unsigned char*)(a.ws + WS_DKT);
    const bf16* gU = (const bf16*)(a.ws + WS_DUT); const float* gGL = (const float*)(a.ws + WS_DGL);
    for (int it = F.vcu; it < (2 * LAT_B + CTX_B) * 2 * NH; it += F.G) {
        int tid_ = F.tid; asm volatile("" : "+v"(tid_));
        const int lane = tid_ & 63, fr = lane & 15, fq = lane >> 4;
        const int r4 = lane >> 4, s16 = lane & 15, r8 = lane >> 3, s8 = lane & 7;
        int seq, dir, h, half = 0;
        if (it < 2 * LAT_B * 2 * NH) { half = it & 1; const int j = it >> 1; seq = CTX_B + j / (2 * NH); dir = (j / NH) & 1; h = j % NH; }
        else { const int j = it - 2 * LAT_B * 2 * NH; seq = j / (2 * NH); dir = (j / NH) & 1; h = j % NH; }
        const bool lat = seq >= CTX_B;
        const bool active = lat ? (wave < 4) : true;
        const int dvc = (lat ? half * 64 : 0) + (wave & (lat ? 3 : 7)) * 16 + fr;
        const int Ls = lat ? LAT_L : CTX_L, row0 = lat ? NCTX + (seq - CTX_B) * LAT_L : seq * CTX_L, nch = Ls / 64;
        const int cbase = lat ? 64 + (seq - CTX_B) * 16 : seq * 4;
        f32x4 S[8];
        if (lat) {
            const float* s0 = a.in[I_STATE] + ((((size_t)(seq - CTX_B) * 2 + e) * 2 + dir) * NH + h) * 128 * 128;
#pragma unroll
            for (int mf = 0; mf < 8; ++mf)
#pragma unroll
                for (int r = 0; r < 4; ++r) S[mf][r] = s0[(size_t)(mf * 16 + 4 * fq + r) * 128 + dvc];
        } else {
#pragma unroll
            for (int mf = 0; mf < 8; ++mf) S[mf] = (f32x4){0.f, 0.f, 0.f, 0.f};
        }
        float* O = (float*)(a.ws + (dir ? WS_OB : WS_OF));
#define DN_STAGE(bufi, rec_) do { LAS unsigned char* sb_ = L + (bufi) * BUF; const size_t ro_ = (size_t)(rec_); \
        _Pragma("unroll") for (int p_ = 0; p_ < 2; ++p_) { const int pc_ = wave + 8 * p_; const int rw_ = pc_ * 4 + r4; const int so_ = rw_ * 256 + ((s16 ^ (rw_ & 15)) << 4); \
            __builtin_amdgcn_global_load_lds((const unsigned*)(gW + ro_ * 16384 + so_), (LAS unsigned*)(sb_ + oW + pc_ * 1024), 16, 0, 0); \
            __builtin_amdgcn_global_load_lds((const unsigned*)(gQ + ro_ * 16384 + so_), (LAS unsigned*)(sb_ + oQ + pc_ * 1024), 16, 0, 0); \
            const int rk_ = pc_ * 8 + r8; const int sk_ = rk_ * 128 + ((s8 ^ ((rk_ >> 1) & 7)) << 4); \
            __builtin_amdgcn_global_load_lds((const unsigned*)(gK + ro_ * 16384 + sk_), (LAS unsigned*)(sb_ + oK + pc_ * 1024), 16, 0, 0); } \
        { const int ra_ = wave * 8 + r8; const int sa_ = ra_ * 128 + ((s8 ^ ((ra_ >> 1) & 7)) << 4); \
            __builtin_amdgcn_global_load_lds((const unsigned*)(gA + ro_ * 8192 + sa_), (LAS unsigned*)(sb_ + oA + wave * 1024), 16, 0, 0); } } while (0)
        __syncthreads();
        int rec = (cbase * NH + h) * 2 + dir;
        DN_STAGE(0, rec);
        u32x2 un[4]; float gln;
#pragma unroll
        for (int mf = 0; mf < 4; ++mf) un[mf] = *(const u32x2*)(gU + (size_t)rec * 8192 + dvc * 64 + mf * 16 + 4 * fq);
        gln = gGL[rec];
        for (int c = 0; c < nch; ++c) {
            asm volatile("s_waitcnt vmcnt(0)" ::: "memory");
            __syncthreads();
            u32x2 uc[4]; const float gl = gln;
#pragma unroll
            for (int mf = 0; mf < 4; ++mf) uc[mf] = un[mf];
            if (c + 1 < nch) {
                const int rn = rec + 2 * NH;
                DN_STAGE((c + 1) & 1, rn);
#pragma unroll
                for (int mf = 0; mf < 4; ++mf) un[mf] = *(const u32x2*)(gU + (size_t)rn * 8192 + dvc * 64 + mf * 16 + 4 * fq);
                gln = gGL[rn];
            }
            if (active) {
            bf16x8 Sb[4];
#pragma unroll
            for (int ks = 0; ks < 4; ++ks) {
                u32x4 t; t.x = pk2(S[2 * ks][0], S[2 * ks][1]); t.y = pk2(S[2 * ks][2], S[2 * ks][3]); t.z = pk2(S[2 * ks + 1][0], S[2 * ks + 1][1]); t.w = pk2(S[2 * ks + 1][2], S[2 * ks + 1][3]);
                Sb[ks] = __builtin_bit_cast(bf16x8, t);
            }
#pragma unroll
            for (int mf = 0; mf < 8; ++mf) S[mf] = S[mf] * gl;
            f32x4 vn[4], o[4];
#pragma unroll
            for (int mf = 0; mf < 4; ++mf) {
                vn[mf][0] = __builtin_bit_cast(float, uc[mf].x << 16); vn[mf][1] = __builtin_bit_cast(float, uc[mf].x & 0xffff0000u);
                vn[mf][2] = __builtin_bit_cast(float, uc[mf].y << 16); vn[mf][3] = __builtin_bit_cast(float, uc[mf].y & 0xffff0000u);
                o[mf] = (f32x4){0.f, 0.f, 0.f, 0.f};
            }
            const unsigned sbb = (unsigned)(uintptr_t)L + (unsigned)(c & 1) * BUF;
            const unsigned aWQ = sbb + fr * 256, aAK = sbb + fr * 128;
            unsigned xw[4], xa[2];
#pragma unroll
            for (int ks = 0; ks < 4; ++ks) xw[ks] = (unsigned)(((ks * 4 + fq) ^ fr) << 4);
#pragma unroll
            for (int ks = 0; ks < 2; ++ks) xa[ks] = (unsigned)(((ks * 4 + fq) ^ ((fr >> 1) & 7)) << 4);
#define DN_FADDR(f) (((f) < 32) ? (aWQ + ((((f) & 7) < 4) ? oW : oQ) + ((f) >> 3) * 4096 + xw[(f) & 3]) : (((f) < 40) ? (aAK + oA + (((f) - 32) >> 1) * 2048 + xa[((f) - 32) & 1]) : (aAK + oK + (((f) - 40) >> 1) * 2048 + xa[((f) - 40) & 1])))
            bf16x8 ring[8], Vb[2];
#pragma unroll
            for (int f = 0; f < 7; ++f) { DS_READ128(ring[f], DN_FADDR(f)); }
#pragma unroll
            for (int f = 0; f < 56; ++f) {
                if (f + 7 < 56) { DS_READ128(ring[(f + 7) & 7], DN_FADDR(f + 7)); }
                lgkm_wait((f + 7 < 56) ? 7 : (55 - f));
                asm volatile("" : "+v"(ring[f & 7]));
                __builtin_amdgcn_sched_barrier(0);
                if (f == 32) {
#pragma unroll
                    for (int ks = 0; ks < 2; ++ks) {
                        u32x4 t; t.x = pk2(vn[2 * ks][0], vn[2 * ks][1]); t.y = pk2(vn[2 * ks][2], vn[2 * ks][3]); t.z = pk2(vn[2 * ks + 1][0], vn[2 * ks + 1][1]); t.w = pk2(vn[2 * ks + 1][2], vn[2 * ks + 1][3]);
                        Vb[ks] = __builtin_bit_cast(bf16x8, t);
                    }
                }
                if (f < 32) { const int mf = f >> 3, j = f & 7; if (j < 4) vn[mf] = MFMA16(ring[f & 7], Sb[j], vn[mf]); else o[mf] = MFMA16(ring[f & 7], Sb[j - 4], o[mf]); }
                else if (f < 40) { const int g = f - 32; o[g >> 1] = MFMA16(ring[f & 7], Vb[g & 1], o[g >> 1]); }
                else { const int g = f - 40; S[g >> 1] = MFMA16(ring[f & 7], Vb[g & 1], S[g >> 1]); }
            }
#undef DN_FADDR
#pragma unroll
            for (int mf = 0; mf < 4; ++mf)
#pragma unroll
                for (int r = 0; r < 4; ++r) {
                    const int step = c * 64 + mf * 16 + 4 * fq + r, row = row0 + (dir ? (Ls - 1 - step) : step);
                    O[(size_t)row * 768 + h * 128 + dvc] = o[mf][r];
                }
            }
            rec += 2 * NH;
        }
#undef DN_STAGE
        if (!lat) {
            float* so = a.out + (size_t)M * D + ((((size_t)seq * 2 + e) * 2 + dir) * NH + h) * 128 * 128;
#pragma unroll
            for (int mf = 0; mf < 8; ++mf)
#pragma unroll
                for (int r = 0; r < 4; ++r) so[(size_t)(mf * 16 + 4 * fq + r) * 128 + dvc] = S[mf][r];
        }
    }
    __syncthreads();
}

__device__ __forceinline__ void phase_dn_fin(Frame& F, int e) {
    const CAS Args& a = *F.a;
    const bf16* P = (const bf16*)(a.ws + WS_P);
    const float* OF = (const float*)(a.ws + WS_OF); const float* OB = (const float*)(a.ws + WS_OB);
    bf16* Y = (bf16*)(a.ws + WS_Y);
    const float* nw = a.in[I_DNNW] + e * 128;
    const int gw = F.vcu * 8 + F.wave, NGW = F.G * 8;
    for (int row = gw; row < M; row += NGW) {
        const int c2 = F.lane * 2;
        f32x2 v[NH]; unsigned zr[NH]; float ss[NH];
#pragma unroll
        for (int h = 0; h < NH; ++h) {
            const size_t o = (size_t)row * 768 + h * 128 + c2;
            v[h] = *(const f32x2*)(OF + o) + *(const f32x2*)(OB + o);
            zr[h] = *(const unsigned*)(P + (size_t)row * LDP + 2560 + h * 128 + c2);
            ss[h] = v[h][0] * v[h][0] + v[h][1] * v[h][1];
        }
#pragma unroll
        for (int o = 1; o < 64; o <<= 1) {
#pragma unroll
            for (int h = 0; h < NH; ++h) ss[h] += __shfl_xor(ss[h], o);
        }
        const f32x2 w = *(const f32x2*)(nw + c2);
#pragma unroll
        for (int h = 0; h < NH; ++h) {
            const float rs = rsq_f(ss[h] * (1.f / 128.f) + EPS);
            const f32x2 z = {__builtin_bit_cast(float, zr[h] << 16), __builtin_bit_cast(float, zr[h] & 0xffff0000u)};
            *(unsigned*)(Y + (size_t)row * D + 256 + h * 128 + c2) = pk2(v[h][0] * rs * w[0] * silu_f(z[0]), v[h][1] * rs * w[1] * silu_f(z[1]));
        }
    }
    const float* pw = a.in[I_POOLW] + (size_t)e * 4 * 64 * 64; const float* ps = a.in[I_POOLS] + e * 256;
    LAS float* xs = (LAS float*)F.lds;
    LAS float* dl = xs + 112 * 64;
    LAS float* wl = dl + 96 * 65;
    for (int it = F.vcu; it < (M / 96) * 4; it += F.G) {
        const int blk = it >> 2, g = it & 3, r0 = blk * 96;
        __syncthreads();
        for (int i = F.tid; i < 112 * 16; i += 512) {
            const int rr = i >> 4, c4 = (i & 15) * 4, row = r0 - 8 + rr;
            const bool in = (row >= 0) && (row < M);
            const u32x2 pr = in ? *(const u32x2*)(P + (size_t)row * LDP + g * 64 + c4) : (u32x2){0, 0};
            *(LAS f32x4*)(xs + rr * 64 + c4) = (f32x4){__builtin_bit_cast(float, pr.x << 16), __builtin_bit_cast(float, pr.x & 0xffff0000u), __builtin_bit_cast(float, pr.y << 16), __builtin_bit_cast(float, pr.y & 0xffff0000u)};
        }
        for (int i = F.tid; i < 1024; i += 512) *(LAS f32x4*)(wl + i * 4) = *(const f32x4*)(pw + g * 4096 + i * 4);
        __syncthreads();
        for (int u = F.tid; u < 96 * 8; u += 512) {
            const int t = u >> 3, c8 = (u & 7) * 8, row = r0 + t, half = 1 << g; int s0, Ls; seq_of_row(row, s0, Ls);
            const int tl = row - s0;
            const int lo = max(tl - half, 0), hi = min(tl + half, Ls);
            float sum[8];
#pragma unroll
            for (int q = 0; q < 8; ++q) sum[q] = 0.f;
            for (int p = lo; p < hi; ++p) {
                const LAS float* xr = xs + (p - tl + t + 8) * 64 + c8;
                const f32x4 a0 = *(const LAS f32x4*)xr, a1 = *(const LAS f32x4*)(xr + 4);
#pragma unroll
                for (int q = 0; q < 4; ++q) { sum[q] += a0[q]; sum[4 + q] += a1[q]; }
            }
            const float inv = rcp_f((float)(hi - lo));
            const LAS float* xc = xs + (t + 8) * 64 + c8;
#pragma unroll
            for (int q = 0; q < 8; ++q) dl[t * 65 + c8 + q] = sum[q] * inv - xc[q];
        }
        __syncthreads();
        for (int u = F.tid; u < 96 * 8; u += 512) {
            const int t = u >> 3, e8 = (u & 7) * 8;
            float y[8];
#pragma unroll
            for (int q = 0; q < 8; ++q) y[q] = 0.f;
            for (int c = 0; c < 64; ++c) {
                const float d = dl[t * 65 + c];
                const f32x4 w0 = *(const LAS f32x4*)(wl + c * 64 + e8), w1 = *(const LAS f32x4*)(wl + c * 64 + e8 + 4);
#pragma unroll
                for (int q = 0; q < 4; ++q) { y[q] += d * w0[q]; y[4 + q] += d * w1[q]; }
            }
            const f32x4 s0v = *(const f32x4*)(ps + g * 64 + e8), s1v = *(const f32x4*)(ps + g * 64 + e8 + 4);
            u32x4 o; o.x = pk2(y[0] * s0v[0], y[1] * s0v[1]); o.y = pk2(y[2] * s0v[2], y[3] * s0v[3]); o.z = pk2(y[4] * s1v[0], y[5] * s1v[1]); o.w = pk2(y[6] * s1v[2], y[7] * s1v[3]);
            *(u32x4*)(Y + (size_t)(r0 + t) * D + g * 64 + e8) = o;
        }
    }
    __syncthreads();
}

struct EpiOdd {
    bf16* G; float* ZR; float* ZI; float* ST; Pre pre;
    template <int NFRAG> struct Hold { PreHold ph; };
    template <int NFRAG> __device__ __forceinline__ void preload(Hold<NFRAG>& h, int, int, int tid, int row0, int col0) const { pre_fetch(pre, h.ph, tid, row0, col0, 32 * NFRAG); }
    template <int NFRAG> __device__ __forceinline__ void stage(const Hold<NFRAG>& h, LAS float* sc, int tid) const { pre_write(h.ph, sc, tid, 32 * NFRAG); }
    template <int NFRAG> __device__ __forceinline__ void operator()(f32x4 (&acc)[3][NFRAG], const Hold<NFRAG>&, int row, int colq, int fq, const LAS float* sc, int lrow, int lcol) const {
        const int ct = colq >> 8;
        constexpr int RB = 32 * NFRAG, PB = RB + 16;
        const int wm = lrow / 48, wn = lcol / (16 * NFRAG), fr = lrow - wm * 48, lane = fq * 16 + fr;
        LAS unsigned char* img = (LAS unsigned char*)sc + 8192 + (wm * 2 + wn) * (48 * PB);
        if (ct < 6) {
#pragma unroll
            for (int mf = 0; mf < 3; ++mf) {
                const int rr = row + mf * 16; float s1 = 0.f, s2 = 0.f;
                const float rs = sc[lrow + mf * 16]; const LAS float* bp = sc + 256 + cond_of_row(rr) * (32 * NFRAG) + lcol;
#pragma unroll
                for (int nf = 0; nf < NFRAG; ++nf) {
                    const f32x4 v = acc[mf][nf] * rs + *(const LAS f32x4*)(bp + nf * 16);
                    const float g0 = gelu_tanh(v[0]), g1 = gelu_tanh(v[1]), g2 = gelu_tanh(v[2]), g3 = gelu_tanh(v[3]);
                    u32x2 w; w.x = pk2(g0, g1); w.y = pk2(g2, g3);
                    *(LAS u32x2*)(img + (mf * 16 + fr) * PB + nf * 32 + fq * 8) = w;
                    s1 += (g0 + g1) + (g2 + g3); s2 += (g0 * g0 + g1 * g1) + (g2 * g2 + g3 * g3);
                }
                if (ct >= 3) {
                    s1 += __shfl_xor(s1, 16); s1 += __shfl_xor(s1, 32); s2 += __shfl_xor(s2, 16); s2 += __shfl_xor(s2, 32);
                    if (fq == 0) { atomicAdd(ST + (size_t)rr * 2, s1); atomicAdd(ST + (size_t)rr * 2 + 1, s2); }
                }
            }
            image_store<RB, PB>(img, (unsigned char*)(G + (size_t)(row - fr) * 1536 + (colq - fq * 4)), (size_t)1536 * 2, lane);
        } else {
            float* Z = (ct == 6) ? ZR : ZI; const int cb = colq - ct * 256;
#pragma unroll
            for (int mf = 0; mf < 3; ++mf) {
                const int rr = row + mf * 16; const float rs = sc[lrow + mf * 16]; const LAS float* bp = sc + 256 + cond_of_row(rr) * (32 * NFRAG) + lcol;
#pragma unroll
                for (int nf = 0; nf < NFRAG; ++nf) *(f32x4*)(Z + (size_t)rr * 256 + cb + nf * 16) = acc[mf][nf] * rs + *(const LAS f32x4*)(bp + nf * 16);
            }
        }
    }
};

constexpr double c_pi = 3.14159265358979323846;
constexpr double c_sin_poly(double x) { double t = x, s = x; for (int i = 1; i < 14; ++i) { t *= -x * x / ((2 * i) * (2 * i + 1)); s += t; } return s; }
constexpr double c_cos_poly(double x) { double t = 1, s = 1; for (int i = 1; i < 14; ++i) { t *= -x * x / ((2 * i - 1) * (2 * i)); s += t; } return s; }
constexpr int c_bitrev(int x, int n) { int r = 0; for (int b = 1; b < n; b <<= 1) { r = (r << 1) | (x & 1); x >>= 1; } return r; }
template <int N, int HALF, int BASE, int J>
__device__ __forceinline__ void fft_bf(float (&re)[N], float (&im)[N]) {
    constexpr int ia = BASE + J, ib = ia + HALF;
    constexpr float c = (float)c_cos_poly(c_pi * J / HALF), s = (float)c_sin_poly(c_pi * J / HALF);
    const float ar = re[ia], ai = im[ia], br = re[ib], bi = im[ib];
    re[ia] = ar + br; im[ia] = ai + bi;
    const float dr = ar - br, di = ai - bi;
    if constexpr (J == 0) { re[ib] = dr; im[ib] = di; }
    else if constexpr (2 * J == HALF) { re[ib] = di; im[ib] = -dr; }
    else { re[ib] = dr * c + di * s; im[ib] = di * c - dr * s; }
    if constexpr (J + 1 < HALF) fft_bf<N, HALF, BASE, J + 1>(re, im);
    else if constexpr (BASE + 2 * HALF < N) fft_bf<N, HALF, BASE + 2 * HALF, 0>(re, im);
    else if constexpr (HALF > 1) fft_bf<N, HALF / 2, 0, 0>(re, im);
}
template <int R, int P>
__device__ __forceinline__ void fa_store(const float (&zr)[R], const float (&zi)[R], float* BR, float* BI, int row0, int n2, int col, const LAS float* twN) {
    constexpr int k1 = c_bitrev(P, R);
    const int t = k1 * n2; const float c = twN[t], s = twN[R * R + t];
    const size_t o = (size_t)(row0 + k1 * R + n2) * 256 + col;
    BR[o] = c * zr[P] + s * zi[P]; BI[o] = c * zi[P] - s * zr[P];
    if constexpr (P + 1 < R) fa_store<R, P + 1>(zr, zi, BR, BI, row0, n2, col, twN);
}
template <int R>
__device__ __forceinline__ void fourier_a_item(const float* ZR, const float* ZI, float* BR, float* BI, int row0, int n2, const LAS float* twN, int col) {
    float zr[R], zi[R];
#pragma unroll
    for (int n1 = 0; n1 < R; ++n1) { const size_t o = (size_t)(row0 + R * n1 + n2) * 256 + col; zr[n1] = ZR[o]; zi[n1] = ZI[o]; }
    fft_bf<R, R / 2, 0, 0>(zr, zi);
    fa_store<R, 0>(zr, zi, BR, BI, row0, n2, col, twN);
}
template <int R, int P>
__device__ __forceinline__ void fc_store(const float (&br)[R], bf16* Y, int row0, int k1, int col) {
    constexpr int k2 = c_bitrev(P, R);
    Y[(size_t)(row0 + k1 + R * k2) * D + 768 + col] = (bf16)f2bf(br[P] * (1.0f / R));
    if constexpr (P + 1 < R) fc_store<R, P + 1>(br, Y, row0, k1, col);
}
template <int R>
__device__ __forceinline__ void fourier_c_item(const float* BR, const float* BI, bf16* Y, int row0, int k1, int col) {
    float br[R], bi[R];
#pragma unroll
    for (int n2 = 0; n2 < R; ++n2) { const size_t o = (size_t)(row0 + k1 * R + n2) * 256 + col; br[n2] = BR[o]; bi[n2] = BI[o]; }
    fft_bf<R, R / 2, 0, 0>(br, bi);
    fc_store<R, 0>(br, Y, row0, k1, col);
}
__device__ __forceinline__ void fourier_tables(LAS float* tw, int tid) {
    for (int i = tid; i < 1024; i += 512) { const float x = (float)i * (1.f / 512.f); tw[64 + i] = cospif(x); tw[64 + 1024 + i] = sinpif(x); }
    if (tid < 256) { const float x = (float)tid * (1.f / 128.f); tw[2144 + tid] = cospif(x); tw[2144 + 256 + tid] = sinpif(x); }
    if (tid < 32) { const float x = (float)tid * (1.f / 16.f); tw[tid] = cospif(x); tw[32 + tid] = sinpif(x); }
    if (tid < 16) { const float x = (float)tid * (1.f / 8.f); tw[2112 + tid] = cospif(x); tw[2112 + 16 + tid] = sinpif(x); }
}

__device__ __forceinline__ void phase_odd_mix(Frame& F, int j) {
    const CAS Args& a = *F.a;
    const bf16* G = (const bf16*)(a.ws + WS_P); bf16* Y = (bf16*)(a.ws + WS_Y);
    const float* ZR = (const float*)(a.ws + WS_ZR); const float* ZI = (const float*)(a.ws + WS_ZI);
    float* BR = (float*)(a.ws + WS_QN); float* BI = (float*)(a.ws + WS_KN);
    const float* ST = (const float*)(a.ws + WS_CTL + CTL_ST_OFF) + (size_t)j * M * 2;
    LAS unsigned char* L = F.lds;
    LAS float* tw = (LAS float*)(L + 65536);
    fourier_tables(tw, F.tid);
    __syncthreads();
    const int wave = F.wave;
    constexpr int NA_LAT = LAT_B * 32 / 2, NSGU = (M / 128) * NH, NA_CTX = CTX_B * 16 / 2;
    for (int it = F.vcu; it < NA_LAT + NSGU + NA_CTX; it += F.G) {
        int tid_ = F.tid; asm volatile("" : "+v"(tid_));
        if (it < NA_LAT) { const int q = it * 2 + (tid_ >> 8); fourier_a_item<32>(ZR, ZI, BR, BI, NCTX + (q >> 5) * LAT_L, q & 31, tw + 64, tid_ & 255); continue; }
        if (it >= NA_LAT + NSGU) { const int q = (it - NA_LAT - NSGU) * 2 + (tid_ >> 8); fourier_a_item<16>(ZR, ZI, BR, BI, (q >> 4) * CTX_L, q & 15, tw + 2144, tid_ & 255); continue; }
        const int q = it - NA_LAT, ch = q / NH, h = q % NH, r0 = ch * 128;
        const int lane = tid_ & 63, fr = lane & 15, fq = lane >> 4;
        __syncthreads();
        {
            const int s = tid_ >> 2, cq = tid_ & 3, row = r0 + s;
            const float s1 = ST[(size_t)row * 2], s2 = ST[(size_t)row * 2 + 1];
            const float mu = s1 * (1.f / 768.f), var = s2 * (1.f / 768.f) - mu * mu, rstd = rsq_f(fmaxf(var, 0.f) + EPS);
            const bf16* gp = G + (size_t)row * 1536 + 768 + h * 128 + cq * 32;
            const float* nw = a.in[I_SGUN] + j * 768 + h * 128 + cq * 32;
#pragma unroll
            for (int v8 = 0; v8 < 4; ++v8) {
                const u32x4 raw = *(const u32x4*)(gp + v8 * 8);
                const unsigned wds[4] = {raw.x, raw.y, raw.z, raw.w};
#pragma unroll
                for (int e2 = 0; e2 < 4; ++e2) {
                    const float g0 = __builtin_bit_cast(float, wds[e2] << 16), g1 = __builtin_bit_cast(float, wds[e2] & 0xffff0000u);
                    const int c0 = cq * 32 + v8 * 8 + e2 * 2;
                    const float v0 = (g0 - mu) * rstd * nw[v8 * 8 + e2 * 2], v1 = (g1 - mu) * rstd * nw[v8 * 8 + e2 * 2 + 1];
                    *(LAS bf16*)(L + c0 * 256 + (((s >> 3) ^ (c0 & 15)) << 4) + (s & 7) * 2) = (bf16)f2bf(v0);
                    *(LAS bf16*)(L + (c0 + 1) * 256 + (((s >> 3) ^ ((c0 + 1) & 15)) << 4) + (s & 7) * 2) = (bf16)f2bf(v1);
                }
            }
        }
        __syncthreads();
        {
            const bf16* Wb = (const bf16*)(a.ws + WS_SGUW) + ((size_t)j * NH + h) * 16384;
            f32x4 acc[8];
#pragma unroll
            for (int pf = 0; pf < 8; ++pf) acc[pf] = (f32x4){0.f, 0.f, 0.f, 0.f};
#pragma unroll
            for (int ks = 0; ks < 4; ++ks) {
                const bf16x8 av = *(const LAS bf16x8*)(L + (wave * 16 + fr) * 256 + (((ks * 4 + fq) ^ fr) << 4));
#pragma unroll
                for (int pf = 0; pf < 8; ++pf) {
                    const bf16x8 bw = *(const bf16x8*)(Wb + (pf * 16 + fr) * 128 + ks * 32 + fq * 8);
                    acc[pf] = MFMA16(av, bw, acc[pf]);
                }
            }
            const float* bs = a.in[I_SGUB] + ((size_t)j * NH + h) * 128;
#pragma unroll
            for (int pf = 0; pf < 8; ++pf) {
                const int p = pf * 16 + fr, row = r0 + p, c = wave * 16 + 4 * fq; const float b = bs[p];
                const u32x2 gu = *(const u32x2*)(G + (size_t)row * 1536 + h * 128 + c);
                const float u0 = __builtin_bit_cast(float, gu.x << 16), u1 = __builtin_bit_cast(float, gu.x & 0xffff0000u), u2 = __builtin_bit_cast(float, gu.y << 16), u3 = __builtin_bit_cast(float, gu.y & 0xffff0000u);
                u32x2 o; o.x = pk2(u0 * (acc[pf][0] + b), u1 * (acc[pf][1] + b)); o.y = pk2(u2 * (acc[pf][2] + b), u3 * (acc[pf][3] + b));
                *(u32x2*)(Y + (size_t)row * D + h * 128 + c) = o;
            }
        }
    }
    __syncthreads();
}
__device__ __forceinline__ void phase_odd_fc(Frame& F) {
    const CAS Args& a = *F.a;
    const float* BR = (const float*)(a.ws + WS_QN); const float* BI = (const float*)(a.ws + WS_KN); bf16* Y = (bf16*)(a.ws + WS_Y);
    constexpr int NC_LAT = LAT_B * 32 / 2, NC_CTX = CTX_B * 16 / 2;
    for (int it = F.vcu; it < NC_LAT + NC_CTX; it += F.G) {
        int tid_ = F.tid; asm volatile("" : "+v"(tid_));
        if (it < NC_LAT) { const int q = it * 2 + (tid_ >> 8); fourier_c_item<32>(BR, BI, Y, NCTX + (q >> 5) * LAT_L, q & 31, tid_ & 255); }
        else { const int q = (it - NC_LAT) * 2 + (tid_ >> 8); fourier_c_item<16>(BR, BI, Y, (q >> 4) * CTX_L, q & 15, tid_ & 255); }
    }
    __syncthreads();
}

constexpr int STEPS = 9, N_PHASES = 2 + DEPTH * STEPS + 1;
__device__ __forceinline__ bool phase_active(int ph) {
    if (ph < 2 || ph == N_PHASES - 1) return true;
    const int l = (ph - 2) / STEPS, st = (ph - 2) % STEPS;
    return !((l & 1) && st == 5);
}
__device__ __forceinline__ void run_phase(Frame& F, int ph) {
    const CAS Args& a = *F.a; unsigned char* ws = a.ws;
    if (ph == 0) { phase_setup(F); return; }
    if (ph == 1) { phase_init(F); return; }
    if (ph == N_PHASES - 1) { phase_final(F, F.grp); return; }
    const int l = (ph - 2) / STEPS, st = (ph - 2) % STEPS, e = l >> 1;
    bf16* XS = (bf16*)(ws + WS_HN); bf16* HH = (bf16*)(ws + WS_HH); float* X = (float*)(ws + WS_X); float* P = (float*)(ws + WS_P);
    const bf16* Y = (const bf16*)(ws + WS_Y); const float* mod = (const float*)(ws + WS_MOD);
    float* ssb = (float*)(ws + WS_CTL + CTL_SS_OFF); const float* biasb = (const float*)(ws + WS_BIAS);
#define PRE_OF(s_) Pre{ssb + (size_t)(s_) * M, biasb + (size_t)(s_) * 3 * NBMAX}
    switch (st) {
        case 0: { EpiUp E{HH, PRE_OF(3 * l)}; gemm_phase<11, EpiUp>(F, XS, (const bf16*)(ws + WS_WUP + (size_t)(l * 2) * WUP_SZ), D, NUP, E); } break;
        case 1: { EpiRes E{X, mod, l, 2, 0.5f, XS, ssb + (size_t)(3 * l + 1) * M, a.in[I_MIXN] + l * D, l, 1}; gemm_phase<4, EpiRes>(F, HH, (const bf16*)(ws + WS_WDN + (size_t)(l * 2) * WDN_SZ), FF, D, E); } break;
        case 2: { if ((l & 1) == 0) { EpiStore E{(bf16*)(ws + WS_P), (float*)(ws + WS_AG), PRE_OF(3 * l + 1)}; gemm_phase<7, EpiStore>(F, XS, (const bf16*)(ws + WS_EVIN + (size_t)e * EVIN_SZ), D, P_EVEN_PAD, E); }
                  else { EpiOdd EO{(bf16*)(ws + WS_P), (float*)(ws + WS_ZR), (float*)(ws + WS_ZI), (float*)(ws + WS_CTL + CTL_ST_OFF) + (size_t)e * M * 2, PRE_OF(3 * l + 1)};
                         gemm_phase<8, EpiOdd>(F, XS, (const bf16*)(ws + WS_ODIN + (size_t)e * ODIN_SZ), D, 2048, EO); } } break;
        case 3: if ((l & 1) == 0) phase_dn_prep(F, e); else phase_odd_mix(F, e); break;
        case 4: if ((l & 1) == 0) phase_dn_scan(F, e); else phase_odd_fc(F); break;
        case 5: if ((l & 1) == 0) phase_dn_fin(F, e); break;
        case 6: { EpiRes E{X, mod, l, 5, 1.0f, XS, ssb + (size_t)(3 * l + 2) * M, a.in[I_F2N] + l * D, l, 2}; gemm_phase<4, EpiRes>(F, Y, (const bf16*)(ws + ((l & 1) ? WS_ODOUT : WS_EVOUT) + (size_t)e * SQ_SZ), D, D, E); } break;
        case 7: { EpiUp E{HH, PRE_OF(3 * l + 2)}; gemm_phase<11, EpiUp>(F, XS, (const bf16*)(ws + WS_WUP + (size_t)(l * 2 + 1) * WUP_SZ), D, NUP, E); } break;
        case 8: { const bool last = (l == DEPTH - 1);
                  EpiRes E{X, mod, l, 8, 0.5f, XS, last ? nullptr : ssb + (size_t)(3 * l + 3) * M, a.in[I_F1N] + (last ? l : l + 1) * D, last ? l : l + 1, 0};
                  gemm_phase<4, EpiRes>(F, HH, (const bf16*)(ws + WS_WDN + (size_t)(l * 2 + 1) * WDN_SZ), FF, D, E); } break;
    }
#undef PRE_OF
}

__global__ void __launch_bounds__(512, 2) mk_fwd(Args args) {
    extern __shared__ __attribute__((aligned(16))) unsigned char lds_raw[];
    Frame F;
    F.lds = (LAS unsigned char*)lds_raw;
    F.tid = threadIdx.x; F.lane = F.tid & 63; F.wave = __builtin_amdgcn_readfirstlane(F.tid >> 6);
    F.G = gridDim.x; { const int bx = blockIdx.x; F.vcu = (F.G % 8 == 0) ? (bx % 8) * (F.G / 8) + bx / 8 : bx; }
    const CAS Args* ap = (const CAS Args*)__builtin_amdgcn_kernarg_segment_ptr();
    F.a = ap;
    const int ph_lo = ap->ph_lo, ph_hi = ap->ph_hi;
    unsigned char* ws0 = ap->ws;
    volatile LAS unsigned* MISC = (volatile LAS unsigned*)(F.lds + LDS_MISC);
    if (F.tid < 64) MISC[F.tid] = 0u;
    __syncthreads();
    const bool multi = (ph_hi - ph_lo) > 1;
    XcdBarrier bar; bar.bar = (unsigned*)(ws0 + WS_CTL) + CW_BAR; bar.x = 0; bar.st = MISC + 8;
    if (multi) bar = xcd_barrier_post((unsigned*)(ws0 + WS_CTL) + CW_BAR, MISC + 8);
    unsigned* ctl = (unsigned*)(ws0 + WS_CTL);
    if (F.tid == 0) __hip_atomic_store(ctl + CW_GXCC + F.vcu, xb_xcc_id() + 1u, __ATOMIC_RELAXED, __HIP_MEMORY_SCOPE_AGENT);
    F.grp = false;
    for (int ph = ph_lo; ph < ph_hi; ++ph) {
        { const CAS Args* a2 = ap; asm volatile("" : "+s"(a2)); F.a = a2; }
        { int t_ = threadIdx.x; asm volatile("" : "+v"(t_)); F.tid = t_; F.lane = t_ & 63; F.wave = __builtin_amdgcn_readfirstlane(t_ >> 6); }
        if (!phase_active(ph)) continue;
        run_phase(F, ph);
        if (ph + 1 >= ph_hi) break;
        bool local = false;
        if (ph >= 2 && ph < N_PHASES - 1) { const int st = (ph - 2) % STEPS; local = (st == 0 || st == 1 || st >= 6); }
        if (local && F.grp) group_barrier(ctl, F.vcu >> 3);
        else xcd_barrier(bar);
        if (ph == 0 && multi && F.G == 256) {
            unsigned ok = 1u;
            for (int i = F.lane; i < 256; i += 64) { const unsigned mine = xb_ld(ctl + CW_GXCC + i), first = xb_ld(ctl + CW_GXCC + (i & ~7)); if (mine == 0u || mine != first) ok = 0u; }
            F.grp = (__ballot(ok != 0u) == ~0ull);
        }
    }
}

extern "C" void kernel_launch(void* const* d_in, const int* in_sizes, int n_in, void* d_out, int out_size, void* d_ws, size_t ws_size, hipStream_t stream) {
    static int grid = 0;
    if (grid == 0) {
        if (n_in != 31 || ws_size < WS_END) { fprintf(stderr, "kernel_launch: unexpected n_in %d or ws_size %zu (need %zu)\n", n_in, ws_size, (size_t)WS_END); grid = -1; return; }
        int dev = 0, cus = 0;
        if (hipGetDevice(&dev) != hipSuccess || hipDeviceGetAttribute(&cus, hipDeviceAttributeMultiprocessorCount, dev) != hipSuccess) { grid = -1; return; }
        if (hipFuncSetAttribute((const void*)mk_fwd, hipFuncAttributeMaxDynamicSharedMemorySize, LDS_BYTES) != hipSuccess) { fprintf(stderr, "kernel_launch: hipFuncSetAttribute failed\n"); grid = -1; return; }
        (void)hipGetLastError();
        grid = cus;
    }
    if (grid < 0) return;
    (void)hipMemsetAsync((char*)d_ws + WS_CTL, 0, CTL_BYTES, stream);
    (void)hipMemsetAsync((char*)d_ws + WS_MOD, 0, (size_t)4 * 3 * 9216 * 4, stream);
    (void)hipMemsetAsync((char*)d_ws + WS_BIAS, 0, (size_t)12 * 3 * NBMAX * 4, stream);
    Args a{};
    for (int i = 0; i < 31; ++i) a.in[i] = (const float*)d_in[i];
    a.out = (float*)d_out; a.ws = (unsigned char*)d_ws;
#if ONE_LAUNCH
    a.ph_lo = 0; a.ph_hi = N_PHASES;
    hipLaunchKernelGGL(mk_fwd, dim3(grid), dim3(512), LDS_BYTES, stream, a);
#else
    for (int ph = 0; ph < N_PHASES; ++ph) {
        a.ph_lo = ph; a.ph_hi = ph + 1;
        hipLaunchKernelGGL(mk_fwd, dim3(grid), dim3(512), LDS_BYTES, stream, a);
    }
#endif
}
```

Before: 1.863 ms.

## Interleave GEMM staging with MFMAs, overlap pooling with DeltaNet, merge memsets

Several unrelated changes land together. The GEMM now issues its global-to-LDS staging loads one piece per MFMA fragment step, and its two-stage path gets a new uniform-stage layout. The pooling mixer is split into work items that run alongside the DeltaNet prep and scan phases, and the sequence-gating weights are staged through LDS. Input preparation, including the position embedding and first RMSNorm stats, moves into the first layer phase, group barriers switch to generation counters with an optional acquire, the SwiGLU epilogue uses exp2 with prescaled constants, and three memsets become one. The goal is to cut phase count, barrier cost and launch overhead, at the cost of more complex scheduling and possible load imbalance.

```diff
diff --git a/kernel.hip b/kernel.hip
--- a/kernel.hip
+++ b/kernel.hip
@@ -26,8 +26,8 @@
 constexpr int NSEQ = CTX_B + LAT_B;
 
 constexpr size_t MiB = 1u << 20;
-constexpr size_t WS_CTL = 0, CTL_BYTES = 1 * MiB;
-constexpr size_t WS_MOD = 1 * MiB;
+constexpr size_t WS_CTL = 0, CTL_BYTES = 819200;
+constexpr size_t WS_MOD = 819200;
 constexpr size_t WS_WUP = 2 * MiB, WUP_SZ = 11 * MiB;
 constexpr size_t WS_WDN = 90 * MiB, WDN_SZ = 5632 * 1024;
 constexpr size_t WS_EVIN = 134 * MiB, EVIN_SZ = 7 * MiB;
@@ -43,16 +43,17 @@
 constexpr size_t WS_AG = 419 * MiB, WS_BT = 420 * MiB;
 constexpr size_t WS_ZR = 421 * MiB, WS_ZI = 427 * MiB, WS_SPEC = 433 * MiB;
 constexpr size_t WS_DW = 439 * MiB, WS_DQ = 457 * MiB, WS_DAI = 475 * MiB, WS_DKT = 484 * MiB, WS_DUT = 502 * MiB, WS_DGL = 520 * MiB;
-constexpr size_t WS_BIAS = 521 * MiB;
+constexpr size_t WS_BIAS = 1261568;
 constexpr size_t WS_END = 522 * MiB;
 
 constexpr size_t CTL_ST_OFF = 262144;
 constexpr size_t CTL_SS_OFF = 524288;
 constexpr int NBMAX = 5632;
-constexpr size_t WS_SGUW = 1 * MiB + 512 * 1024;
+constexpr size_t WS_SGUW = 521 * MiB;
 constexpr int CW_GXCC = 8192;
 constexpr int CW_GCNT = 16384;
 constexpr int CW_BAR = 4096;
+constexpr int CW_POOLQ = 20480;
 
 constexpr int LDS_MAIN = 160768;
 constexpr int LDS_MISC = LDS_MAIN;
@@ -136,17 +137,17 @@
     __syncthreads();
 }
 
-__device__ __forceinline__ void group_barrier(unsigned* ctl, int group) {
+__device__ __forceinline__ void group_barrier(unsigned* ctl, int group, bool acquire, unsigned gen) {
     asm volatile("s_waitcnt vmcnt(0)" ::: "memory");
     __syncthreads();
     if (threadIdx.x == 0) {
         unsigned* cnt = ctl + CW_GCNT + 64 * group;
         __builtin_amdgcn_s_waitcnt(0);
-        const unsigned old = xb_add(cnt, 1u), target = (old / 8u + 1u) * 8u;
+        (void)__hip_atomic_fetch_add(cnt, 1u, __ATOMIC_RELAXED, __HIP_MEMORY_SCOPE_AGENT);
+        const unsigned target = 8u * gen;
         unsigned sp = 0;
         while (xb_ld(cnt) < target) { __builtin_amdgcn_s_sleep(1); if (++sp > (1u << 22)) break; }
-        __builtin_amdgcn_fence(__ATOMIC_ACQUIRE, "agent");
-        asm volatile("s_waitcnt vmcnt(0)" ::: "memory");
+        if (acquire) { __builtin_amdgcn_fence(__ATOMIC_ACQUIRE, "agent"); asm volatile("s_waitcnt vmcnt(0)" ::: "memory"); }
     }
     __syncthreads();
 }
@@ -174,17 +175,28 @@
                  case 7: asm volatile("s_waitcnt vmcnt(7)" ::: "memory"); break; case 8: asm volatile("s_waitcnt vmcnt(8)" ::: "memory"); break;
                  case 9: asm volatile("s_waitcnt vmcnt(9)" ::: "memory"); break; default: asm volatile("s_waitcnt vmcnt(0)" ::: "memory"); break; }
 }
+template <int AUX>
+__device__ __forceinline__ void glds_piece(const char* ubase, unsigned voff, LAS unsigned char* dst) {
+    asm volatile("" : "+s"(ubase), "+v"(voff));
+    __builtin_amdgcn_global_load_lds((const unsigned*)(ubase + voff), (LAS unsigned*)dst, 16, 0, AUX);
+}
+constexpr int AUX_ACT = 16, AUX_W = 0;
 template <int NFRAG, class Epi>
-__device__ __forceinline__ void gemm_tile(LAS unsigned char* lds, const int tid, const bf16* A, const bf16* Bt, int K, int row0, int col0, const Epi& E) {
-    constexpr int BN = 32 * NFRAG, NPB = BN / 8, A_BYTES = 192 * 128, B_BYTES = BN * 128, STAGE = A_BYTES + B_BYTES, NBI = (NPB + 7) / 8;
-    constexpr int NS = (3 * STAGE <= LDS_MAIN) ? 3 : 2;
-    static_assert(NS * STAGE <= LDS_MAIN, "LDS");
+__device__ __forceinline__ void gemm_tile(LAS unsigned char* lds, const int tid_in, const bf16* A, const bf16* Bt, int K, int row0, int col0, const Epi& E) {
+    int tid = tid_in; asm volatile("" : "+v"(tid));
+    constexpr int BN = 32 * NFRAG, NPB = BN / 8, A_BYTES = 192 * 128, B_BYTES = BN * 128, NBI = (NPB + 7) / 8;
+    constexpr int NS = (3 * (A_BYTES + B_BYTES) <= LDS_MAIN) ? 3 : 2;
+    constexpr bool UNI = (NS == 2);
+    constexpr int STAGE = A_BYTES + (UNI ? NBI * 8192 : B_BYTES);
+    constexpr bool ILV = true;
+    static_assert(NS * STAGE <= LDS_MAIN, "LDS"); static_assert(2 * NFRAG >= 3 + NBI, "one staging piece per fragment step");
     const int lane = tid & 63, wid = __builtin_amdgcn_readfirstlane(tid >> 6), wm = wid >> 1, wn = wid & 1, fr = lane & 15, fq = lane >> 4;
     const int r = lane >> 3, slot = lane & 7;
     const int srow = wid * 8 + r;
     const int chunk = slot ^ ((srow >> 1) & 7);
-    const char* gA = (const char*)(A + (size_t)(row0 + srow) * K) + chunk * 16;
-    const char* gB = (const char*)(Bt + (size_t)(col0 + srow) * K) + chunk * 16;
+    const unsigned voff = (unsigned)(r * K * 2 + chunk * 16);
+    const char* gA = (const char*)(A + (size_t)(row0 + wid * 8) * K);
+    const char* gB = (const char*)(Bt + (size_t)(col0 + wid * 8) * K);
     const size_t pstep = (size_t)64 * K * 2;
     const int nt = K / 64;
     const int nbw = (NPB - wid + 7) / 8;
@@ -206,24 +218,32 @@
 
 #define GEMM_STAGE(buf, t) do { LAS unsigned char* sA_ = lds + (buf) * STAGE + wid * 1024; \
         _Pragma("unroll") for (int i_ = 0; i_ < 3; ++i_) \
-            __builtin_amdgcn_global_load_lds((const unsigned*)(gA + i_ * pstep + (size_t)(t) * 128), (LAS unsigned*)(sA_ + i_ * 8192), 16, 0, 0); \
-        _Pragma("unroll") for (int i_ = 0; i_ < NBI; ++i_) if (wid + 8 * i_ < NPB) \
-            __builtin_amdgcn_global_load_lds((const unsigned*)(gB + i_ * pstep + (size_t)(t) * 128), (LAS unsigned*)(sA_ + A_BYTES + i_ * 8192), 16, 0, 0); } while (0)
-
+            glds_piece<AUX_ACT>(gA + i_ * pstep + (size_t)(t) * 128, voff, sA_ + i_ * 8192); \
+        _Pragma("unroll") for (int i_ = 0; i_ < NBI; ++i_) if (UNI || wid + 8 * i_ < NPB) \
+            glds_piece<AUX_W>(gB + i_ * pstep + (size_t)(t) * 128, voff, sA_ + A_BYTES + i_ * 8192); } while (0)
+
+#define GEMM_PIECE(buf, j) do { LAS unsigned char* sP_ = lds + (buf) * STAGE + wid * 1024; \
+        if ((j) < 3) glds_piece<AUX_ACT>(gA + (j) * pstep, voff, sP_ + (j) * 8192); \
+        else if (UNI || wid + 8 * ((j) - 3) < NPB) glds_piece<AUX_W>(gB + ((j) - 3) * pstep, voff, sP_ + A_BYTES + ((j) - 3) * 8192); } while (0)
     GEMM_STAGE(0, 0);
     if (NS == 3) GEMM_STAGE(1, 1);
+    gA += (NS == 3) ? 256 : 128; gB += (NS == 3) ? 256 : 128;
     int sbuf = 0;
     for (int t = 0; t < nt; ++t) {
         if (NS == 3) {
             if (t + 1 < nt) { if (nbw == NBI) vm_wait(3 + NBI); else vm_wait(3 + NBI - 1); } else vm_wait(0);
             __builtin_amdgcn_s_barrier();
-            if (t + 2 < nt) { const int nb_ = (sbuf >= 1) ? sbuf - 1 : 2; GEMM_STAGE(nb_, t + 2); }
         } else {
             asm volatile("s_waitcnt vmcnt(0)" ::: "memory");
             __syncthreads();
-            if (t + 1 < nt) GEMM_STAGE((t + 1) & 1, t + 1);
-        }
-        {
+        }
+        const int tn = (NS == 3) ? t + 2 : t + 1;
+        const int nbuf = (NS == 3) ? ((sbuf >= 1) ? sbuf - 1 : 2) : (sbuf ^ 1);
+        const bool do_st = tn < nt;
+        if (!ILV) { if (do_st) { GEMM_STAGE(nbuf, 0); } }
+        if (UNI && !do_st) { gA -= 128; gB -= 128; }
+        asm volatile("" : "+s"(gA), "+s"(gB));
+        if (NS == 3) {
             const unsigned sbo = (unsigned)sbuf * STAGE;
             const unsigned aA0 = ldsb + sbo + offA[0], aA1 = ldsb + sbo + offA[1], aB0 = ldsb + sbo + offB[0], aB1 = ldsb + sbo + offB[1];
             bf16x8 af[2][3], bq[4];
@@ -244,15 +264,48 @@
                 const int kk = (f >= NFRAG) ? 1 : 0, nf = f - kk * NFRAG;
 #pragma unroll
                 for (int mf = 0; mf < 3; ++mf) acc[mf][nf] = __builtin_amdgcn_mfma_f32_16x16x32_bf16(bq[f & 3], af[kk][mf], acc[mf][nf], 0, 0, 0);
+                if (f < 3 + NBI) { if (do_st) GEMM_PIECE(nbuf, f); }
+            }
+        } else {
+            const unsigned sbo = (unsigned)sbuf * STAGE;
+            const unsigned aA0 = ldsb + sbo + offA[0], aA1 = ldsb + sbo + offA[1], aB0 = ldsb + sbo + offB[0], aB1 = ldsb + sbo + offB[1];
+            bf16x8 af[3], bq[3];
+#pragma unroll
+            for (int mf = 0; mf < 3; ++mf) { DS_READ128(af[mf], aA0 + mf * 2048); }
+            constexpr int TOT = 2 * NFRAG;
+#pragma unroll
+            for (int f = 0; f < 2; ++f) { DS_READ128(bq[f], aB0 + f * 2048); }
+#pragma unroll
+            for (int f = 0; f < TOT; ++f) {
+                if (f + 2 < TOT) { const int g = f + 2; DS_READ128(bq[g % 3], ((g >= NFRAG) ? aB1 + (g - NFRAG) * 2048 : aB0 + g * 2048)); }
+                const int outstanding = (f == NFRAG) ? 1 : ((f + 2 < TOT) ? 2 : (TOT - 1 - f));
+                lgkm_wait(outstanding);
+                asm volatile("" : "+v"(bq[f % 3]));
+                if (f == NFRAG) asm volatile("" : "+v"(af[0]), "+v"(af[1]), "+v"(af[2]));
+                __builtin_amdgcn_sched_barrier(0);
+                const int nf = (f >= NFRAG) ? f - NFRAG : f;
+#pragma unroll
+                for (int mf = 0; mf < 3; ++mf) acc[mf][nf] = __builtin_amdgcn_mfma_f32_16x16x32_bf16(bq[f % 3], af[mf], acc[mf][nf], 0, 0, 0);
+                if (f == NFRAG - 1) {
+                    __builtin_amdgcn_sched_barrier(0);
+#pragma unroll
+                    for (int mf = 0; mf < 3; ++mf) { DS_READ128(af[mf], aA1 + mf * 2048); }
+                }
+                if (f < 3 + NBI) GEMM_PIECE(nbuf, f);
             }
         }
         sbuf = (sbuf + 1 == NS) ? 0 : sbuf + 1;
+        gA += 128; gB += 128;
     }
 #undef GEMM_STAGE
+#undef GEMM_PIECE
+    if (UNI) asm volatile("s_waitcnt vmcnt(0)" ::: "memory");
     __syncthreads();
-    E.template stage<NFRAG>(hold, (LAS float*)lds, tid);
+    int te = tid; asm volatile("" : "+v"(te));
+    const int fre = te & 15, fqe = (te >> 4) & 3;
+    E.template stage<NFRAG>(hold, (LAS float*)lds, te);
     __syncthreads();
-    E.template operator()<NFRAG>(acc, hold, row0 + wm * 48 + fr, col0 + wn * NFRAG * 16 + fq * 4, fq, (const LAS float*)lds, wm * 48 + fr, wn * NFRAG * 16 + fq * 4);
+    E.template operator()<NFRAG>(acc, hold, row0 + wm * 48 + fre, col0 + wn * NFRAG * 16 + fqe * 4, fqe, (const LAS float*)lds, wm * 48 + fre, wn * NFRAG * 16 + fqe * 4);
     asm volatile("s_waitcnt vmcnt(0)" ::: "memory");
     __syncthreads();
 }
@@ -269,7 +322,7 @@
 struct Pre { const float* ss; const float* bias; };
 struct PreHold { float rs, b[3]; };
 __device__ __forceinline__ void pre_fetch(const Pre& p, PreHold& h, int tid, int row0, int col0, int BN) {
-    h.rs = (tid < 192) ? p.ss[row0 + tid] : 0.f;
+    h.rs = (tid < 192) ? __hip_atomic_load(p.ss + row0 + tid, __ATOMIC_RELAXED, __HIP_MEMORY_SCOPE_AGENT) : 0.f;
 #pragma unroll
     for (int q = 0; q < 3; ++q) { const int i = tid + 512 * q; const int c = i / BN, j = i - c * BN; h.b[q] = (i < 3 * BN) ? p.bias[c * NBMAX + col0 + j] : 0.f; }
 }
@@ -282,7 +335,12 @@
     bf16* H; Pre pre;
     template <int NFRAG> struct Hold { PreHold ph; };
     template <int NFRAG> __device__ __forceinline__ void preload(Hold<NFRAG>& h, int, int, int tid, int row0, int col0) const { pre_fetch(pre, h.ph, tid, row0, col0, 32 * NFRAG); }
-    template <int NFRAG> __device__ __forceinline__ void stage(const Hold<NFRAG>& h, LAS float* sc, int tid) const { pre_write(h.ph, sc, tid, 32 * NFRAG); }
+    template <int NFRAG> __device__ __forceinline__ void stage(const Hold<NFRAG>& h, LAS float* sc, int tid) const {
+        constexpr int BN = 32 * NFRAG;
+        if (tid < 192) sc[tid] = rsq_f(h.ph.rs * (1.f / D) + EPS);
+#pragma unroll
+        for (int q = 0; q < 3; ++q) { const int i = tid + 512 * q; if (i < 3 * BN) { const int j = i % BN; sc[256 + i] = h.ph.b[q] * ((j & 2) ? -0.6931471805599453f : -1.4426950408889634f); } }
+    }
     template <int NFRAG> __device__ __forceinline__ void operator()(f32x4 (&acc)[3][NFRAG], const Hold<NFRAG>&, int row, int colq, int fq, const LAS float* sc, int lrow, int lcol) const {
         constexpr int RB = 16 * NFRAG;
         const int wm = lrow / 48, wn = lcol / (16 * NFRAG), fr = lrow - wm * 48;
@@ -290,11 +348,15 @@
 #pragma unroll
         for (int mf = 0; mf < 3; ++mf) {
             const int rr = row + mf * 16; const float rs = sc[lrow + mf * 16];
+            const f32x4 rsv = {rs * -1.4426950408889634f, rs * -1.4426950408889634f, rs * -0.6931471805599453f, rs * -0.6931471805599453f};
             const LAS float* bp = sc + 256 + cond_of_row(rr) * (32 * NFRAG) + lcol;
 #pragma unroll
             for (int nf = 0; nf < NFRAG; ++nf) {
-                const f32x4 v = acc[mf][nf] * rs + *(const LAS f32x4*)(bp + nf * 16);
-                *(LAS unsigned*)(img + (mf * 16 + fr) * RB + nf * 16 + fq * 4) = pk2(silu_f(v[0]) * v[2], silu_f(v[1]) * v[3]);
+                const f32x4 v = acc[mf][nf] * rsv + *(const LAS f32x4*)(bp + nf * 16);
+                const f32x2 gs = {v[0], v[1]}, us = {v[2], v[3]};
+                const f32x2 den = (f32x2){__builtin_amdgcn_exp2f(gs[0]), __builtin_amdgcn_exp2f(gs[1])} + (f32x2){1.f, 1.f};
+                const f32x2 hv = (gs * (f32x2){rcp_f(den[0]), rcp_f(den[1])}) * us;
+                *(LAS unsigned*)(img + (mf * 16 + fr) * RB + nf * 16 + fq * 4) = pk2(hv[0], hv[1]);
             }
         }
         const int lane = fq * 16 + fr;
@@ -412,7 +474,7 @@
         const int nl = (lane >> 3) + 8 * j, n = n0 + nl; const LAS float* s = scr + (8 * c) * 65 + nl;
         u32x4 o; o.x = pk2(s[0 * 65], s[1 * 65]); o.y = pk2(s[2 * 65], s[3 * 65]); o.z = pk2(s[4 * 65], s[5 * 65]); o.w = pk2(s[6 * 65], s[7 * 65]);
         const int dr = (mode == 0) ? n : ((n >> 1) * 4 + (n & 1) + (mode == 2 ? 2 : 0));
-        if (n < N) *(u32x4*)(WT + (size_t)dr * K + k0 + 8 * c) = o;
+        if (n < N) __builtin_nontemporal_store(o, (u32x4*)(WT + (size_t)dr * K + k0 + 8 * c));
     }
     if (biasp) {
         float b0 = 0.f, b1 = 0.f, b2 = 0.f;
@@ -467,44 +529,6 @@
         }
         __syncthreads();
     }
-    {
-        const int gw = F.vcu * 8 + F.wave, NGW = F.G * 8;
-        for (int it = gw; it < 2 * NH * 16384 / 512; it += NGW) {
-            const float* sp = a.in[I_SGUW] + (size_t)it * 512 + F.lane * 8;
-            const f32x4 x0 = *(const f32x4*)sp, x1 = *(const f32x4*)(sp + 4);
-            u32x4 o; o.x = pk2(x0[0], x0[1]); o.y = pk2(x0[2], x0[3]); o.z = pk2(x1[0], x1[1]); o.w = pk2(x1[2], x1[3]);
-            *(u32x4*)((bf16*)(ws + WS_SGUW) + (size_t)it * 512 + F.lane * 8) = o;
-        }
-        __syncthreads();
-    }
-    {
-        const int gw = F.vcu * 8 + F.wave, NGW = F.G * 8;
-        for (int it = gw; it < 2 * (P_EVEN_PAD - P_EVEN); it += NGW) {
-            const int e = it / (P_EVEN_PAD - P_EVEN), rr = P_EVEN + it % (P_EVEN_PAD - P_EVEN);
-            u32x4* p = (u32x4*)((bf16*)(ws + WS_EVIN + (size_t)e * EVIN_SZ) + (size_t)rr * D);
-            p[F.lane] = (u32x4){0, 0, 0, 0}; p[64 + F.lane] = (u32x4){0, 0, 0, 0};
-        }
-        float* X = (float*)(ws + WS_X);
-        for (int row = gw; row < M; row += NGW) {
-            float* xo = X + (size_t)row * D;
-            if (row < NCTX) {
-                const f32x4* src = (const f32x4*)(a.in[I_XP] + (size_t)row * D);
-#pragma unroll
-                for (int j = 0; j < 4; ++j) ((f32x4*)xo)[j * 64 + F.lane] = src[j * 64 + F.lane];
-            } else {
-                const int t = (row - NCTX) & (LAT_L - 1); const float pr = (float)(t >> 6), pc = (float)(t & 63);
-                const float* src = a.in[I_XS] + (size_t)(row - NCTX) * D;
-#pragma unroll
-                for (int j = 0; j < 16; ++j) {
-                    const int ch = j * 64 + F.lane, seg = ch >> 8, i = ch & 255;
-                    const float freq = expf(-9.210340371976184f * (float)i * (1.0f / 256.0f));
-                    const float ang = ((seg < 2) ? pr : pc) * freq;
-                    const float pe = (seg & 1) ? cosf(ang) : sinf(ang);
-                    xo[ch] = src[ch] + pe;
-                }
-            }
-        }
-    }
 }
 
 __device__ __forceinline__ const bf16* sub_weight(unsigned char* ws, int s, int& N) {
@@ -517,6 +541,61 @@
     const CAS Args& a = *F.a; unsigned char* ws = a.ws;
     const float* mod = (const float*)(ws + WS_MOD);
     const int gw = F.vcu * 8 + F.wave, NGW = F.G * 8;
+    {
+        for (int it = gw; it < 2 * NH * 16384 / 512; it += NGW) {
+            const float* sp = a.in[I_SGUW] + (size_t)it * 512 + F.lane * 8;
+            const f32x4 x0 = __builtin_nontemporal_load((const f32x4*)sp), x1 = __builtin_nontemporal_load((const f32x4*)(sp + 4));
+            u32x4 o; o.x = pk2(x0[0], x0[1]); o.y = pk2(x0[2], x0[3]); o.z = pk2(x1[0], x1[1]); o.w = pk2(x1[2], x1[3]);
+            *(u32x4*)((bf16*)(ws + WS_SGUW) + (size_t)it * 512 + F.lane * 8) = o;
+        }
+        for (int it = gw; it < 2 * (P_EVEN_PAD - P_EVEN); it += NGW) {
+            const int e = it / (P_EVEN_PAD - P_EVEN), rr = P_EVEN + it % (P_EVEN_PAD - P_EVEN);
+            u32x4* p = (u32x4*)((bf16*)(ws + WS_EVIN + (size_t)e * EVIN_SZ) + (size_t)rr * D);
+            p[F.lane] = (u32x4){0, 0, 0, 0}; p[64 + F.lane] = (u32x4){0, 0, 0, 0};
+        }
+    }
+    {
+        float* X = (float*)(ws + WS_X); bf16* XS = (bf16*)(ws + WS_HN);
+        float* ss = (float*)(ws + WS_CTL + CTL_SS_OFF);
+        const float* nw = a.in[I_F1N];
+        for (int row = gw; row < M; row += NGW) {
+            f32x4 v[4];
+            if (row < NCTX) {
+                const f32x4* src = (const f32x4*)(a.in[I_XP] + (size_t)row * D);
+#pragma unroll
+                for (int j = 0; j < 4; ++j) v[j] = __builtin_nontemporal_load(src + j * 64 + F.lane);
+            } else {
+                const int t = (row - NCTX) & (LAT_L - 1); const float pr = (float)(t >> 6), pc = (float)(t & 63);
+                const f32x4* src = (const f32x4*)(a.in[I_XS] + (size_t)(row - NCTX) * D);
+#pragma unroll
+                for (int j = 0; j < 4; ++j) {
+                    const f32x4 sv = __builtin_nontemporal_load(src + j * 64 + F.lane);
+#pragma unroll
+                    for (int q = 0; q < 4; ++q) {
+                        const int ch = (j * 64 + F.lane) * 4 + q, seg = ch >> 8, i = ch & 255;
+                        const float freq = expf(-9.210340371976184f * (float)i * (1.0f / 256.0f));
+                        const float ang = ((seg < 2) ? pr : pc) * freq;
+                        const float pe = (seg & 1) ? cosf(ang) : sinf(ang);
+                        v[j][q] = sv[q] + pe;
+                    }
+                }
+            }
+            float sq = 0.f;
+#pragma unroll
+            for (int j = 0; j < 4; ++j) { ((f32x4*)(X + (size_t)row * D))[j * 64 + F.lane] = v[j]; sq += v[j][0] * v[j][0] + v[j][1] * v[j][1] + v[j][2] * v[j][2] + v[j][3] * v[j][3]; }
+            sq = wave_sum(sq);
+            if (F.lane == 0) ss[row] = sq;
+            const float* mb = mod + ((size_t)(0 * 3 + cond_of_row(row)) * 9 + 1) * 1024;
+            u32x2* o = (u32x2*)(XS + (size_t)row * D) + F.lane;
+#pragma unroll
+            for (int j = 0; j < 4; ++j) {
+                const int k = (64 * j + F.lane) * 4;
+                const f32x4 h = v[j] * *(const f32x4*)(nw + k) * (*(const f32x4*)(mb + k) + 1.0f);
+                u32x2 pkd; pkd.x = pk2(h[0], h[1]); pkd.y = pk2(h[2], h[3]);
+                o[64 * j] = pkd;
+            }
+        }
+    }
     {
         LAS float* T = (LAS float*)F.lds;
         LAS float* wt = T + 64 * 128;
@@ -526,14 +605,18 @@
         for (int it = F.vcu; it < 2 * 4 * 16; it += F.G) {
             const int j = it >> 6, g = (it >> 4) & 3, k0 = (it & 15) * 64;
             const float* Wg = a.in[I_FNETW] + ((size_t)j * 4 + g) * 4096;
+            LAS float* wgl = tw + 128;
+            for (int i = F.tid; i < 1024; i += 512) *(LAS f32x4*)(wgl + i * 4) = *(const f32x4*)(Wg + i * 4);
+            __syncthreads();
             {
                 const int c = F.tid >> 3, eb = (F.tid & 7) * 8;
                 float ac[8], as[8];
 #pragma unroll
                 for (int q = 0; q < 8; ++q) { ac[q] = 0.f; as[q] = 0.f; }
+#pragma unroll 8
                 for (int m = 0; m < 64; ++m) {
                     const int idx = (m * c) & 63; const float cs = tw[idx], sn = tw[64 + idx];
-                    const f32x4 w0 = *(const f32x4*)(Wg + m * 64 + eb), w1 = *(const f32x4*)(Wg + m * 64 + eb + 4);
+                    const f32x4 w0 = *(const LAS f32x4*)(wgl + m * 64 + eb), w1 = *(const LAS f32x4*)(wgl + m * 64 + eb + 4);
 #pragma unroll
                     for (int q = 0; q < 4; ++q) { ac[q] += cs * w0[q]; ac[4 + q] += cs * w1[q]; as[q] -= sn * w0[q]; as[4 + q] -= sn * w1[q]; }
                 }
@@ -584,7 +667,17 @@
         static_assert(IT_G == IT_D, "decode");
         constexpr int PER_FFN = 2 * IT_G + IT_D;
         constexpr int TOT = 8 * PER_FFN + 2 * (IT_EVIN + IT_SQ + IT_ODIN + IT_SQ);
-        for (int it = gw; it < TOT; it += NGW) {
+        constexpr int SPLIT = 9 * 2048;
+        const bool skew = (F.G == 256);
+        constexpr int TAIL_B = 1280;
+        for (int pass = 0; pass < 2; ++pass) {
+          int lo, hi, st;
+          if (!skew) { lo = gw; hi = TOT; st = NGW; }
+          else if (pass == 0) { lo = gw; hi = SPLIT; st = NGW; }
+          else if (F.vcu >= 128) { lo = SPLIT + (gw - 1024); hi = SPLIT + TAIL_B; st = 1024; }
+          else { lo = SPLIT + TAIL_B + gw; hi = TOT; st = 1024; }
+          if (pass && !skew) break;
+          for (int it = lo; it < hi; it += st) {
             int r = it; const float* W; bf16* WT; int K, N, mode, ldw = 0, sub_s = -1;
             if (r < 8 * PER_FFN) {
                 const int f = r / PER_FFN, l = f >> 1, s = f & 1; r -= f * PER_FFN;
@@ -607,28 +700,7 @@
             const float* shp = nullptr; float* biasp = nullptr;
             if (sub_s >= 0) { shp = (const float*)(ws + WS_MOD) + ((size_t)((sub_s / 3) * 3) * 9 + (sub_s % 3) * 3) * 1024; biasp = (float*)(ws + WS_BIAS) + (size_t)sub_s * 3 * NBMAX; }
             transpose_item(W, K, N, ldw ? ldw : N, WT, mode, scr, r, F.lane, shp, biasp);
-        }
-    }
-    {
-        const float* X = (const float*)(ws + WS_X); bf16* XS = (bf16*)(ws + WS_HN);
-        float* ss = (float*)(ws + WS_CTL + CTL_SS_OFF);
-        const float* nw = a.in[I_F1N];
-        for (int row = gw; row < M; row += NGW) {
-            const f32x4* xr = (const f32x4*)(X + (size_t)row * D) + F.lane;
-            f32x4 v[4]; float s = 0.f;
-#pragma unroll
-            for (int j = 0; j < 4; ++j) { v[j] = xr[64 * j]; s += v[j][0] * v[j][0] + v[j][1] * v[j][1] + v[j][2] * v[j][2] + v[j][3] * v[j][3]; }
-            s = wave_sum(s);
-            if (F.lane == 0) ss[row] = s;
-            const float* mb = mod + ((size_t)(0 * 3 + cond_of_row(row)) * 9 + 1) * 1024;
-            u32x2* o = (u32x2*)(XS + (size_t)row * D) + F.lane;
-#pragma unroll
-            for (int j = 0; j < 4; ++j) {
-                const int k = (64 * j + F.lane) * 4;
-                const f32x4 h = v[j] * *(const f32x4*)(nw + k) * (*(const f32x4*)(mb + k) + 1.0f);
-                u32x2 pkd; pkd.x = pk2(h[0], h[1]); pkd.y = pk2(h[2], h[3]);
-                o[64 * j] = pkd;
-            }
+          }
         }
     }
 }
@@ -667,6 +739,17 @@
 }
 #define MFMA16(a, b, c) __builtin_amdgcn_mfma_f32_16x16x32_bf16((a), (b), (c), 0, 0, 0)
 
+__device__ __forceinline__ bool prep_task(int vcu, int G, int t, int& rec, bool& reuse) {
+    if (G != 256) { rec = vcu + G * t; reuse = false; return rec < 1152; }
+    int p, d;
+    if (t < 4) { p = vcu + 256 * (t >> 1); d = t & 1; reuse = (d != 0); }
+    else if (t == 4 && vcu < 128) { p = 512 + (vcu >> 1); d = vcu & 1; reuse = false; }
+    else { rec = 0; reuse = false; return false; }
+    int cc = p / NH; const int h = p - cc * NH;
+    if (d) cc = (cc < 64) ? ((cc & ~3) | (3 - (cc & 3))) : (64 + (((cc - 64) & ~15) | (15 - ((cc - 64) & 15))));
+    rec = (cc * NH + h) * 2 + d;
+    return true;
+}
 __device__ __forceinline__ void phase_dn_prep(Frame& F, int e) {
     const CAS Args& a = *F.a;
     const bf16* P = (const bf16*)(a.ws + WS_P); const float* GT = (const float*)(a.ws + WS_AG);
@@ -676,23 +759,32 @@
     constexpr int KB = 0, QB = 16384, VBT = 32768, KGT = 49152, KDT = 65536, AIo = 81920, MM = 90112, TT = 98304, TN = 106496, MD = 114688, XT = 118784, SM = 139264, VB16 = 140288;
     LAS float* sm = (LAS float*)(L + SM);
     const int wave = F.wave;
-    for (int rec = F.vcu; rec < 1152; rec += F.G) {
+    float cwp[3], arawp = 0.f, brawp = 0.f;
+#define PREP_FETCH(rec_) do { const int t_ = F.tid, dir_ = (rec_) & 1, h_ = ((rec_) >> 1) % NH, cc_ = (rec_) / (2 * NH); int r0_, L_, c_; dn_item_decode(cc_, r0_, L_, c_); \
+        _Pragma("unroll") for (int q_ = 0; q_ < 3; ++q_) { const int i_ = t_ + 512 * q_; const int part = i_ / 384, r_ = i_ % 384, tap = r_ >> 7, ch = r_ & 127; cwp[q_] = (i_ < 1152) ? cw[tap * 2304 + part * 768 + h_ * 128 + ch] : 0.f; } \
+        if (wave == 0) { const int ln_ = t_ & 63; const int row_ = r0_ + (dir_ ? (L_ - 1 - (c_ * 64 + ln_)) : (c_ * 64 + ln_)); arawp = GT[(size_t)row_ * 24 + 12 + dir_ * 6 + h_]; brawp = GT[(size_t)row_ * 24 + dir_ * 6 + h_]; } } while (0)
+    { int rec0; bool ru0; if (prep_task(F.vcu, F.G, 0, rec0, ru0)) PREP_FETCH(rec0); }
+    for (int tk = 0; ; ++tk) {
+        int rec; bool reuse;
+        if (!prep_task(F.vcu, F.G, tk, rec, reuse)) break;
         int tid_ = F.tid; asm volatile("" : "+v"(tid_));
         const int lane = tid_ & 63, fr = lane & 15, fq = lane >> 4;
         const int dir = rec & 1, h = (rec >> 1) % NH, cc = rec / (2 * NH);
         int row0, Ls, c; dn_item_decode(cc, row0, Ls, c);
         __syncthreads();
-        for (int i_ = tid_; i_ < 1152; i_ += 512) { const int part = i_ / 384, r_ = i_ % 384, tap = r_ >> 7, ch = r_ & 127; ((LAS float*)(L + CWL))[i_] = cw[tap * 2304 + part * 768 + h * 128 + ch]; }
+#pragma unroll
+        for (int q_ = 0; q_ < 3; ++q_) { const int i_ = tid_ + 512 * q_; if (i_ < 1152) ((LAS float*)(L + CWL))[i_] = cwp[q_]; }
         if (wave == 0) {
-            const int row = row0 + (dir ? (Ls - 1 - (c * 64 + lane)) : (c * 64 + lane));
-            const float araw = GT[(size_t)row * 24 + 12 + dir * 6 + h], braw = GT[(size_t)row * 24 + dir * 6 + h];
+            const float araw = arawp, braw = brawp;
             const float al = a.in[I_ALOG][(e * 2 + dir) * 6 + h], dtb = a.in[I_DTB][(e * 2 + dir) * 6 + h];
-            float x = -expf(al) * softplus_f(araw + dtb); const float b = sigmoid_f(braw);
+            const float sx = araw + dtb;
+            float x = -__expf(al) * (sx > 20.f ? sx : __logf(1.f + __expf(sx))); const float b = sigmoid_f(braw);
 #pragma unroll
             for (int o = 1; o < 64; o <<= 1) { const float t = __shfl_up(x, o); if (lane >= o) x += t; }
             const float gl = __shfl(x, 63);
-            sm[lane] = x; sm[64 + lane] = b; sm[128 + lane] = expf(x); sm[192 + lane] = expf(gl - x);
-            if (lane == 63) ((float*)(a.ws + WS_DGL))[rec] = expf(x);
+            const float ex = __expf(x);
+            sm[lane] = x; sm[64 + lane] = b; sm[128 + lane] = ex; sm[192 + lane] = __expf(gl - x);
+            if (lane == 63) ((float*)(a.ws + WS_DGL))[rec] = ex;
         }
         __syncthreads();
         {
@@ -700,6 +792,15 @@
             const int row = row0 + (dir ? (Ls - 1 - (c * 64 + i)) : (c * 64 + i));
             const int tl = row - row0; const bool hp = tl > 0, hn = tl < Ls - 1;
             float kf[16], qf[16], vf[16];
+            if (reuse) {
+#pragma unroll
+                for (int hf = 0; hf < 2; ++hf) {
+                    const u32x4 qq = *(const LAS u32x4*)(L + QB + sw256(63 - i, cg * 2 + hf));
+                    const unsigned qa[4] = {qq.x, qq.y, qq.z, qq.w};
+#pragma unroll
+                    for (int d = 0; d < 4; ++d) { qf[hf * 8 + 2 * d] = __builtin_bit_cast(float, qa[d] << 16); qf[hf * 8 + 2 * d + 1] = __builtin_bit_cast(float, qa[d] & 0xffff0000u); }
+                }
+            } else {
 #pragma unroll
             for (int part = 0; part < 3; ++part) {
                 const int pc = 256 + part * 768 + h * 128 + cg * 16;
@@ -712,15 +813,18 @@
                     const u32x4 r0 = hp ? *(const u32x4*)(p1 - LDP + q8 * 8) : (u32x4){0, 0, 0, 0};
                     const u32x4 r2 = hn ? *(const u32x4*)(p1 + LDP + q8 * 8) : (u32x4){0, 0, 0, 0};
                     const unsigned a0[4] = {r0.x, r0.y, r0.z, r0.w}, a1[4] = {r1.x, r1.y, r1.z, r1.w}, a2[4] = {r2.x, r2.y, r2.z, r2.w};
+                    f32x4 w0[2], w1[2], w2[2];
+#pragma unroll
+                    for (int hv = 0; hv < 2; ++hv) { w0[hv] = *(const LAS f32x4*)(wl + q8 * 8 + hv * 4); w1[hv] = *(const LAS f32x4*)(wl + 128 + q8 * 8 + hv * 4); w2[hv] = *(const LAS f32x4*)(wl + 256 + q8 * 8 + hv * 4); }
 #pragma unroll
                     for (int d = 0; d < 4; ++d) {
 #pragma unroll
                         for (int hh = 0; hh < 2; ++hh) {
-                            const int j = q8 * 8 + d * 2 + hh;
+                            const int jj = d * 2 + hh, j = q8 * 8 + jj;
                             const float x0 = __builtin_bit_cast(float, hh ? (a0[d] & 0xffff0000u) : (a0[d] << 16));
                             const float x1 = __builtin_bit_cast(float, hh ? (a1[d] & 0xffff0000u) : (a1[d] << 16));
                             const float x2 = __builtin_bit_cast(float, hh ? (a2[d] & 0xffff0000u) : (a2[d] << 16));
-                            out[j] = silu_f(x0 * wl[j] + x1 * wl[128 + j] + x2 * wl[256 + j]);
+                            out[j] = silu_f(x0 * w0[jj >> 2][jj & 3] + x1 * w1[jj >> 2][jj & 3] + x2 * w2[jj >> 2][jj & 3]);
                         }
                     }
                 }
@@ -737,7 +841,9 @@
                     for (int j = 0; j < 16; ++j) vf[j] = out[j];
                 }
             }
+            }
             const float eg = sm[128 + i];
+            if (!reuse) {
 #pragma unroll
             for (int hf = 0; hf < 2; ++hf) {
                 u32x4 kk, qq, vv;
@@ -748,6 +854,7 @@
                 *(LAS u32x4*)(L + QB + sw256(i, cg * 2 + hf)) = qq;
                 *(LAS u32x4*)(L + VB16 + sw256(i, cg * 2 + hf)) = vv;
             }
+            }
             bf16* QD = (bf16*)(a.ws + WS_DQ) + (size_t)rec * 8192 + i * 128;
 #pragma unroll
             for (int qq = 0; qq < 4; ++qq) {
@@ -759,13 +866,14 @@
         __syncthreads();
         {
             const int kdl = lane & 15, ipl = lane >> 4;
+            const int i0h = 2 * (wave * 4 + ipl);
+            const float be0 = sm[64 + i0h], be1 = sm[65 + i0h], eg0 = sm[128 + i0h], eg1 = sm[129 + i0h], ek0 = sm[192 + i0h], ek1 = sm[193 + i0h];
 #pragma unroll 2
             for (int it8 = 0; it8 < 8; ++it8) {
-                const int combo = wave * 8 + it8, kd = (combo & 7) * 16 + kdl, i0 = 2 * ((combo >> 3) * 4 + ipl);
-                const int a0 = sw256(i0, kd >> 3) + (kd & 7) * 2, a1 = sw256(i0 + 1, kd >> 3) + (kd & 7) * 2;
+                const int combo = wave * 8 + it8, kd = (combo & 7) * 16 + kdl, i0 = i0h;
+                const int a0 = sw256(reuse ? 63 - i0 : i0, kd >> 3) + (kd & 7) * 2, a1 = sw256(reuse ? 62 - i0 : i0 + 1, kd >> 3) + (kd & 7) * 2;
                 const float k0 = __builtin_bit_cast(float, (unsigned)(*(const LAS bf16*)(L + KB + a0)) << 16), k1 = __builtin_bit_cast(float, (unsigned)(*(const LAS bf16*)(L + KB + a1)) << 16);
                 const float v0 = __builtin_bit_cast(float, (unsigned)(*(const LAS bf16*)(L + VB16 + a0)) << 16), v1 = __builtin_bit_cast(float, (unsigned)(*(const LAS bf16*)(L + VB16 + a1)) << 16);
-                const float be0 = sm[64 + i0], be1 = sm[65 + i0], eg0 = sm[128 + i0], eg1 = sm[129 + i0], ek0 = sm[192 + i0], ek1 = sm[193 + i0];
                 *(LAS unsigned*)(L + VBT + e128(kd, i0)) = pk2(v0 * be0, v1 * be1);
                 *(LAS unsigned*)(L + KGT + e128(kd, i0)) = pk2(k0 * be0 * eg0, k1 * be1 * eg1);
                 *(LAS unsigned*)(L + KDT + e128(kd, perm32(i0))) = pk2(k0 * ek0, k1 * ek1);
@@ -780,9 +888,10 @@
             if (nj <= mi) {
 #pragma unroll
                 for (int ks = 0; ks < 4; ++ks) {
-                    const bf16x8 ak = *(const LAS bf16x8*)(L + KB + sw256(mi * 16 + fr, ks * 4 + fq));
-                    const bf16x8 aq = *(const LAS bf16x8*)(L + QB + sw256(mi * 16 + fr, ks * 4 + fq));
-                    const bf16x8 bk = *(const LAS bf16x8*)(L + KB + sw256(nj * 16 + fr, ks * 4 + fq));
+                    const int ra = reuse ? 63 - (mi * 16 + fr) : mi * 16 + fr, rb = reuse ? 63 - (nj * 16 + fr) : nj * 16 + fr;
+                    const bf16x8 ak = *(const LAS bf16x8*)(L + KB + sw256(ra, ks * 4 + fq));
+                    const bf16x8 aq = *(const LAS bf16x8*)(L + QB + sw256(ra, ks * 4 + fq));
+                    const bf16x8 bk = *(const LAS bf16x8*)(L + KB + sw256(rb, ks * 4 + fq));
                     kkacc = MFMA16(ak, bk, kkacc); qkacc = MFMA16(aq, bk, qkacc);
                 }
             }
@@ -844,6 +953,7 @@
             }
             __syncthreads();
         }
+        { int recn; bool run; if (prep_task(F.vcu, F.G, tk + 1, recn, run)) PREP_FETCH(recn); }
         {
             bf16* UT = (bf16*)(a.ws + WS_DUT) + (size_t)rec * 8192;
             bf16* Wn = (bf16*)(a.ws + WS_DW) + (size_t)rec * 8192;
@@ -884,13 +994,85 @@
             }
         }
     }
+#undef PREP_FETCH
+    __syncthreads();
+}
+
+__device__ __forceinline__ void pool_items(Frame& F, int e, int first_cu, int max_items) {
+    const CAS Args& a = *F.a;
+    const bf16* P = (const bf16*)(a.ws + WS_P); bf16* Y = (bf16*)(a.ws + WS_Y);
+    if (F.vcu < first_cu) return;
+    constexpr int PB = 48, NIT = (M / PB) * 4;
+    const float* pw = a.in[I_POOLW] + (size_t)e * 4 * 64 * 64; const float* ps = a.in[I_POOLS] + e * 256;
+    unsigned* qcnt = (unsigned*)(a.ws + WS_CTL) + CW_POOLQ + 64 * e;
+    LAS float* xs = (LAS float*)F.lds;
+    LAS float* dl = xs + (PB + 16) * 64;
+    LAS float* wl = dl + PB * 65;
+    LAS int* nxt = (LAS int*)(wl + 64 * 64);
+    __syncthreads();
+    if (F.tid == 0) *nxt = (int)xb_add(qcnt, 1u);
+    __syncthreads();
+    int it = *nxt, done = 0;
+    while (it < NIT && done < max_items) {
+        const int blk = it >> 2, g = it & 3, r0 = blk * PB;
+        int nx = NIT;
+        if (F.tid == 0 && done + 1 < max_items) nx = (int)xb_add(qcnt, 1u);
+        ++done;
+        __syncthreads();
+        for (int i = F.tid; i < (PB + 16) * 16; i += 512) {
+            const int rr = i >> 4, c4 = (i & 15) * 4, row = r0 - 8 + rr;
+            const bool in = (row >= 0) && (row < M);
+            const u32x2 pr = in ? *(const u32x2*)(P + (size_t)row * LDP + g * 64 + c4) : (u32x2){0, 0};
+            *(LAS f32x4*)(xs + rr * 64 + c4) = (f32x4){__builtin_bit_cast(float, pr.x << 16), __builtin_bit_cast(float, pr.x & 0xffff0000u), __builtin_bit_cast(float, pr.y << 16), __builtin_bit_cast(float, pr.y & 0xffff0000u)};
+        }
+        for (int i = F.tid; i < 1024; i += 512) *(LAS f32x4*)(wl + i * 4) = *(const f32x4*)(pw + g * 4096 + i * 4);
+        __syncthreads();
+        for (int u = F.tid; u < PB * 8; u += 512) {
+            const int t = u >> 3, c8 = (u & 7) * 8, row = r0 + t, half = 1 << g; int s0, Ls; seq_of_row(row, s0, Ls);
+            const int tl = row - s0;
+            const int lo = max(tl - half, 0), hi = min(tl + half, Ls);
+            float sum[8];
+#pragma unroll
+            for (int q = 0; q < 8; ++q) sum[q] = 0.f;
+            for (int p = lo; p < hi; ++p) {
+                const LAS float* xr = xs + (p - tl + t + 8) * 64 + c8;
+                const f32x4 a0 = *(const LAS f32x4*)xr, a1 = *(const LAS f32x4*)(xr + 4);
+#pragma unroll
+                for (int q = 0; q < 4; ++q) { sum[q] += a0[q]; sum[4 + q] += a1[q]; }
+            }
+            const float inv = rcp_f((float)(hi - lo));
+            const LAS float* xc = xs + (t + 8) * 64 + c8;
+#pragma unroll
+            for (int q = 0; q < 8; ++q) dl[t * 65 + c8 + q] = sum[q] * inv - xc[q];
+        }
+        __syncthreads();
+        for (int u = F.tid; u < PB * 8; u += 512) {
+            const int t = u >> 3, e8 = (u & 7) * 8;
+            float y[8];
+#pragma unroll
+            for (int q = 0; q < 8; ++q) y[q] = 0.f;
+            for (int c = 0; c < 64; ++c) {
+                const float d = dl[t * 65 + c];
+                const f32x4 w0 = *(const LAS f32x4*)(wl + c * 64 + e8), w1 = *(const LAS f32x4*)(wl + c * 64 + e8 + 4);
+#pragma unroll
+                for (int q = 0; q < 4; ++q) { y[q] += d * w0[q]; y[4 + q] += d * w1[q]; }
+            }
+            const f32x4 s0v = *(const f32x4*)(ps + g * 64 + e8), s1v = *(const f32x4*)(ps + g * 64 + e8 + 4);
+            u32x4 o; o.x = pk2(y[0] * s0v[0], y[1] * s0v[1]); o.y = pk2(y[2] * s0v[2], y[3] * s0v[3]); o.z = pk2(y[4] * s1v[0], y[5] * s1v[1]); o.w = pk2(y[6] * s1v[2], y[7] * s1v[3]);
+            *(u32x4*)(Y + (size_t)(r0 + t) * D + g * 64 + e8) = o;
+        }
+        if (F.tid == 0) *nxt = nx;
+        __syncthreads();
+        it = *nxt;
+    }
     __syncthreads();
 }
 
 __device__ __forceinline__ void phase_dn_scan(Frame& F, int e) {
     const CAS Args& a = *F.a;
     LAS unsigned char* L = F.lds;
-    constexpr int BUF = 57344, oW = 0, oQ = 16384, oA = 32768, oK = 40960;
+    constexpr int BUF = 57344 + 16384 + 256, oW = 0, oQ = 16384, oA = 32768, oK = 40960, oU = 57344, oG = 73728;
+    static_assert(2 * BUF <= LDS_MAIN, "scan LDS");
     const int wave = F.wave;
     const unsigned char* gW = (const unsigned char*)(a.ws + WS_DW); const unsigned char* gQ = (const unsigned char*)(a.ws + WS_DQ);
     const unsigned char* gA = (const unsigned char*)(a.ws + WS_DAI); const unsigned char* gK = (const unsigned char*)(a.ws + WS_DKT);
@@ -904,6 +1086,7 @@
         else { const int j = it - 2 * LAT_B * 2 * NH; seq = j / (2 * NH); dir = (j / NH) & 1; h = j % NH; }
         const bool lat = seq >= CTX_B;
         const bool active = lat ? (wave < 4) : true;
+        const bool ldr = lat ? (wave >= 4) : true; const int lw = lat ? wave - 4 : wave, nw = lat ? 4 : 8;
         const int dvc = (lat ? half * 64 : 0) + (wave & (lat ? 3 : 7)) * 16 + fr;
         const int Ls = lat ? LAT_L : CTX_L, row0 = lat ? NCTX + (seq - CTX_B) * LAT_L : seq * CTX_L, nch = Ls / 64;
         const int cbase = lat ? 64 + (seq - CTX_B) * 16 : seq * 4;
@@ -918,36 +1101,52 @@
 #pragma unroll
             for (int mf = 0; mf < 8; ++mf) S[mf] = (f32x4){0.f, 0.f, 0.f, 0.f};
         }
-        float* O = (float*)(a.ws + (dir ? WS_OB : WS_OF));
-#define DN_STAGE(bufi, rec_) do { LAS unsigned char* sb_ = L + (bufi) * BUF; const size_t ro_ = (size_t)(rec_); \
-        _Pragma("unroll") for (int p_ = 0; p_ < 2; ++p_) { const int pc_ = wave + 8 * p_; const int rw_ = pc_ * 4 + r4; const int so_ = rw_ * 256 + ((s16 ^ (rw_ & 15)) << 4); \
+        bf16* O = (bf16*)(a.ws + (dir ? WS_OB : WS_OF));
+#define DN_STAGE(bufi, rec_) do { if (ldr) { LAS unsigned char* sb_ = L + (bufi) * BUF; const size_t ro_ = (size_t)(rec_); \
+        _Pragma("unroll") for (int p_ = 0; p_ < 4; ++p_) { const int pc_ = lw + nw * p_; if (pc_ < 16) { const int rw_ = pc_ * 4 + r4; const int so_ = rw_ * 256 + ((s16 ^ (rw_ & 15)) << 4); \
             __builtin_amdgcn_global_load_lds((const unsigned*)(gW + ro_ * 16384 + so_), (LAS unsigned*)(sb_ + oW + pc_ * 1024), 16, 0, 0); \
             __builtin_amdgcn_global_load_lds((const unsigned*)(gQ + ro_ * 16384 + so_), (LAS unsigned*)(sb_ + oQ + pc_ * 1024), 16, 0, 0); \
             const int rk_ = pc_ * 8 + r8; const int sk_ = rk_ * 128 + ((s8 ^ ((rk_ >> 1) & 7)) << 4); \
-            __builtin_amdgcn_global_load_lds((const unsigned*)(gK + ro_ * 16384 + sk_), (LAS unsigned*)(sb_ + oK + pc_ * 1024), 16, 0, 0); } \
-        { const int ra_ = wave * 8 + r8; const int sa_ = ra_ * 128 + ((s8 ^ ((ra_ >> 1) & 7)) << 4); \
-            __builtin_amdgcn_global_load_lds((const unsigned*)(gA + ro_ * 8192 + sa_), (LAS unsigned*)(sb_ + oA + wave * 1024), 16, 0, 0); } } while (0)
+            __builtin_amdgcn_global_load_lds((const unsigned*)(gK + ro_ * 16384 + sk_), (LAS unsigned*)(sb_ + oK + pc_ * 1024), 16, 0, 0); \
+            if (!lat || (pc_ >> 3) == half) __builtin_amdgcn_global_load_lds((const unsigned*)((const unsigned char*)gU + ro_ * 16384 + sk_), (LAS unsigned*)(sb_ + oU + pc_ * 1024), 16, 0, 0); } } \
+        _Pragma("unroll") for (int p_ = 0; p_ < 2; ++p_) { const int pa_ = lw + nw * p_; if (pa_ < 8) { const int ra_ = pa_ * 8 + r8; const int sa_ = ra_ * 128 + ((s8 ^ ((ra_ >> 1) & 7)) << 4); \
+            __builtin_amdgcn_global_load_lds((const unsigned*)(gA + ro_ * 8192 + sa_), (LAS unsigned*)(sb_ + oA + pa_ * 1024), 16, 0, 0); } } \
+        if (lw == 0) __builtin_amdgcn_global_load_lds((const unsigned*)(gGL + ro_), (LAS unsigned*)(sb_ + oG), 4, 0, 0); } } while (0)
         __syncthreads();
         int rec = (cbase * NH + h) * 2 + dir;
         DN_STAGE(0, rec);
-        u32x2 un[4]; float gln;
-#pragma unroll
-        for (int mf = 0; mf < 4; ++mf) un[mf] = *(const u32x2*)(gU + (size_t)rec * 8192 + dvc * 64 + mf * 16 + 4 * fq);
-        gln = gGL[rec];
         for (int c = 0; c < nch; ++c) {
-            asm volatile("s_waitcnt vmcnt(0)" ::: "memory");
-            __syncthreads();
-            u32x2 uc[4]; const float gl = gln;
-#pragma unroll
-            for (int mf = 0; mf < 4; ++mf) uc[mf] = un[mf];
-            if (c + 1 < nch) {
-                const int rn = rec + 2 * NH;
-                DN_STAGE((c + 1) & 1, rn);
-#pragma unroll
-                for (int mf = 0; mf < 4; ++mf) un[mf] = *(const u32x2*)(gU + (size_t)rn * 8192 + dvc * 64 + mf * 16 + 4 * fq);
-                gln = gGL[rn];
+            if (c == 0 || !active) asm volatile("s_waitcnt vmcnt(0)" ::: "memory"); else asm volatile("s_waitcnt vmcnt(16)" ::: "memory");
+            asm volatile("s_waitcnt lgkmcnt(0)" ::: "memory");
+            __builtin_amdgcn_s_barrier();
+            u32x4 oimg[2];
+            const bool drain = lat && ldr && c >= 1;
+            if (drain) {
+                const LAS unsigned char* ib = L + ((c - 1) & 1) * BUF + oU + (half ? 0 : 8192);
+#pragma unroll
+                for (int j_ = 0; j_ < 2; ++j_) oimg[j_] = *(const LAS u32x4*)(ib + (lw + 4 * j_) * 1024 + lane * 16);
+            }
+            if (c + 1 < nch) { const int rn = rec + 2 * NH; DN_STAGE((c + 1) & 1, rn); }
+            if (drain) {
+#pragma unroll
+                for (int j_ = 0; j_ < 2; ++j_) {
+                    const int irow = 8 * (lw + 4 * j_) + (lane >> 3), step = (c - 1) * 64 + irow, row = row0 + (dir ? (Ls - 1 - step) : step);
+                    *(u32x4*)(O + (size_t)row * 768 + h * 128 + half * 64 + (lane & 7) * 8) = oimg[j_];
+                }
             }
             if (active) {
+            const unsigned sbb = (unsigned)(uintptr_t)L + (unsigned)(c & 1) * BUF;
+            u32x2 uc[4]; float gl;
+            {
+                const unsigned aU = sbb + oU + dvc * 128 + (fq & 1) * 8;
+#pragma unroll
+                for (int mf = 0; mf < 4; ++mf) asm volatile("ds_read_b64 %0, %1" : "=v"(uc[mf]) : "v"(aU + (unsigned)(((mf * 2 + (fq >> 1)) ^ ((dvc >> 1) & 7)) << 4)));
+                asm volatile("ds_read_b32 %0, %1" : "=v"(gl) : "v"(sbb + oG));
+                asm volatile("s_waitcnt lgkmcnt(0)" ::: "memory");
+#pragma unroll
+                for (int mf = 0; mf < 4; ++mf) asm volatile("" : "+v"(uc[mf]));
+                asm volatile("" : "+v"(gl));
+            }
             bf16x8 Sb[4];
 #pragma unroll
             for (int ks = 0; ks < 4; ++ks) {
@@ -963,14 +1162,13 @@
                 vn[mf][2] = __builtin_bit_cast(float, uc[mf].y << 16); vn[mf][3] = __builtin_bit_cast(float, uc[mf].y & 0xffff0000u);
                 o[mf] = (f32x4){0.f, 0.f, 0.f, 0.f};
             }
-            const unsigned sbb = (unsigned)(uintptr_t)L + (unsigned)(c & 1) * BUF;
             const unsigned aWQ = sbb + fr * 256, aAK = sbb + fr * 128;
             unsigned xw[4], xa[2];
 #pragma unroll
             for (int ks = 0; ks < 4; ++ks) xw[ks] = (unsigned)(((ks * 4 + fq) ^ fr) << 4);
 #pragma unroll
             for (int ks = 0; ks < 2; ++ks) xa[ks] = (unsigned)(((ks * 4 + fq) ^ ((fr >> 1) & 7)) << 4);
-#define DN_FADDR(f) (((f) < 32) ? (aWQ + ((((f) & 7) < 4) ? oW : oQ) + ((f) >> 3) * 4096 + xw[(f) & 3]) : (((f) < 40) ? (aAK + oA + (((f) - 32) >> 1) * 2048 + xa[((f) - 32) & 1]) : (aAK + oK + (((f) - 40) >> 1) * 2048 + xa[((f) - 40) & 1])))
+#define DN_FADDR(f) (((f) < 32) ? (aWQ + ((((f) >> 2) < 4) ? oW : oQ) + ((f) & 3) * 4096 + xw[((f) >> 2) & 3]) : (((f) < 40) ? (aAK + oA + (((f) - 32) & 3) * 2048 + xa[((f) - 32) >> 2]) : (aAK + oK + (((f) - 40) & 7) * 2048 + xa[((f) - 40) >> 3])))
             bf16x8 ring[8], Vb[2];
 #pragma unroll
             for (int f = 0; f < 7; ++f) { DS_READ128(ring[f], DN_FADDR(f)); }
@@ -987,22 +1185,42 @@
                         Vb[ks] = __builtin_bit_cast(bf16x8, t);
                     }
                 }
-                if (f < 32) { const int mf = f >> 3, j = f & 7; if (j < 4) vn[mf] = MFMA16(ring[f & 7], Sb[j], vn[mf]); else o[mf] = MFMA16(ring[f & 7], Sb[j - 4], o[mf]); }
-                else if (f < 40) { const int g = f - 32; o[g >> 1] = MFMA16(ring[f & 7], Vb[g & 1], o[g >> 1]); }
-                else { const int g = f - 40; S[g >> 1] = MFMA16(ring[f & 7], Vb[g & 1], S[g >> 1]); }
+                if (f < 32) { const int mf = f & 3, j = f >> 2; if (j < 4) vn[mf] = MFMA16(ring[f & 7], Sb[j], vn[mf]); else o[mf] = MFMA16(ring[f & 7], Sb[j - 4], o[mf]); }
+                else if (f < 40) { const int g = f - 32; o[g & 3] = MFMA16(ring[f & 7], Vb[g >> 2], o[g & 3]); }
+                else { const int g = f - 40; S[g & 7] = MFMA16(ring[f & 7], Vb[g >> 3], S[g & 7]); }
             }
 #undef DN_FADDR
+            if (lat) {
+                LAS unsigned char* ib = L + (c & 1) * BUF + oU + (half ? 0 : 8192) + ((wave & 3) * 16 + fr) * 2;
+#pragma unroll
+                for (int mf = 0; mf < 4; ++mf)
+#pragma unroll
+                    for (int r = 0; r < 4; ++r) *(LAS bf16*)(ib + (mf * 16 + 4 * fq + r) * 128) = (bf16)f2bf(o[mf][r]);
+            } else
 #pragma unroll
             for (int mf = 0; mf < 4; ++mf)
 #pragma unroll
                 for (int r = 0; r < 4; ++r) {
                     const int step = c * 64 + mf * 16 + 4 * fq + r, row = row0 + (dir ? (Ls - 1 - step) : step);
-                    O[(size_t)row * 768 + h * 128 + dvc] = o[mf][r];
+                    asm volatile("global_store_short %0, %1, off" :: "v"(O + (size_t)row * 768 + h * 128 + dvc), "v"(pk2(o[mf][r], 0.f)) : "memory");
                 }
             }
             rec += 2 * NH;
         }
 #undef DN_STAGE
+        if (lat) {
+            asm volatile("s_waitcnt lgkmcnt(0)" ::: "memory");
+            __builtin_amdgcn_s_barrier();
+            if (ldr) {
+                const LAS unsigned char* ib = L + ((nch - 1) & 1) * BUF + oU + (half ? 0 : 8192);
+#pragma unroll
+                for (int j_ = 0; j_ < 2; ++j_) {
+                    const u32x4 v_ = *(const LAS u32x4*)(ib + (lw + 4 * j_) * 1024 + lane * 16);
+                    const int irow = 8 * (lw + 4 * j_) + (lane >> 3), step = (nch - 1) * 64 + irow, row = row0 + (dir ? (Ls - 1 - step) : step);
+                    *(u32x4*)(O + (size_t)row * 768 + h * 128 + half * 64 + (lane & 7) * 8) = v_;
+                }
+            }
+        }
         if (!lat) {
             float* so = a.out + (size_t)M * D + ((((size_t)seq * 2 + e) * 2 + dir) * NH + h) * 128 * 128;
 #pragma unroll
@@ -1014,20 +1232,22 @@
     __syncthreads();
 }
 
-__device__ __forceinline__ void phase_dn_fin(Frame& F, int e) {
+__device__ __forceinline__ void phase_dn_fin(Frame& F, int e, bool panel_local) {
     const CAS Args& a = *F.a;
     const bf16* P = (const bf16*)(a.ws + WS_P);
-    const float* OF = (const float*)(a.ws + WS_OF); const float* OB = (const float*)(a.ws + WS_OB);
+    const bf16* OF = (const bf16*)(a.ws + WS_OF); const bf16* OB = (const bf16*)(a.ws + WS_OB);
     bf16* Y = (bf16*)(a.ws + WS_Y);
     const float* nw = a.in[I_DNNW] + e * 128;
-    const int gw = F.vcu * 8 + F.wave, NGW = F.G * 8;
-    for (int row = gw; row < M; row += NGW) {
+    const int gw = panel_local ? (F.vcu & 7) * 8 + F.wave : F.vcu * 8 + F.wave, NGW = panel_local ? 64 : F.G * 8;
+    const int rbeg = panel_local ? (F.vcu >> 3) * 192 : 0, rend = panel_local ? rbeg + 192 : M;
+    for (int row = rbeg + gw; row < rend; row += NGW) {
         const int c2 = F.lane * 2;
         f32x2 v[NH]; unsigned zr[NH]; float ss[NH];
 #pragma unroll
         for (int h = 0; h < NH; ++h) {
             const size_t o = (size_t)row * 768 + h * 128 + c2;
-            v[h] = *(const f32x2*)(OF + o) + *(const f32x2*)(OB + o);
+            const unsigned uf = *(const unsigned*)(OF + o), ub = *(const unsigned*)(OB + o);
+            v[h] = (f32x2){__builtin_bit_cast(float, uf << 16) + __builtin_bit_cast(float, ub << 16), __builtin_bit_cast(float, uf & 0xffff0000u) + __builtin_bit_cast(float, ub & 0xffff0000u)};
             zr[h] = *(const unsigned*)(P + (size_t)row * LDP + 2560 + h * 128 + c2);
             ss[h] = v[h][0] * v[h][0] + v[h][1] * v[h][1];
         }
@@ -1044,57 +1264,6 @@
             *(unsigned*)(Y + (size_t)row * D + 256 + h * 128 + c2) = pk2(v[h][0] * rs * w[0] * silu_f(z[0]), v[h][1] * rs * w[1] * silu_f(z[1]));
         }
     }
-    const float* pw = a.in[I_POOLW] + (size_t)e * 4 * 64 * 64; const float* ps = a.in[I_POOLS] + e * 256;
-    LAS float* xs = (LAS float*)F.lds;
-    LAS float* dl = xs + 112 * 64;
-    LAS float* wl = dl + 96 * 65;
-    for (int it = F.vcu; it < (M / 96) * 4; it += F.G) {
-        const int blk = it >> 2, g = it & 3, r0 = blk * 96;
-        __syncthreads();
-        for (int i = F.tid; i < 112 * 16; i += 512) {
-            const int rr = i >> 4, c4 = (i & 15) * 4, row = r0 - 8 + rr;
-            const bool in = (row >= 0) && (row < M);
-            const u32x2 pr = in ? *(const u32x2*)(P + (size_t)row * LDP + g * 64 + c4) : (u32x2){0, 0};
-            *(LAS f32x4*)(xs + rr * 64 + c4) = (f32x4){__builtin_bit_cast(float, pr.x << 16), __builtin_bit_cast(float, pr.x & 0xffff0000u), __builtin_bit_cast(float, pr.y << 16), __builtin_bit_cast(float, pr.y & 0xffff0000u)};
-        }
-        for (int i = F.tid; i < 1024; i += 512) *(LAS f32x4*)(wl + i * 4) = *(const f32x4*)(pw + g * 4096 + i * 4);
-        __syncthreads();
-        for (int u = F.tid; u < 96 * 8; u += 512) {
-            const int t = u >> 3, c8 = (u & 7) * 8, row = r0 + t, half = 1 << g; int s0, Ls; seq_of_row(row, s0, Ls);
-            const int tl = row - s0;
-            const int lo = max(tl - half, 0), hi = min(tl + half, Ls);
-            float sum[8];
-#pragma unroll
-            for (int q = 0; q < 8; ++q) sum[q] = 0.f;
-            for (int p = lo; p < hi; ++p) {
-                const LAS float* xr = xs + (p - tl + t + 8) * 64 + c8;
-                const f32x4 a0 = *(const LAS f32x4*)xr, a1 = *(const LAS f32x4*)(xr + 4);
-#pragma unroll
-                for (int q = 0; q < 4; ++q) { sum[q] += a0[q]; sum[4 + q] += a1[q]; }
-            }
-            const float inv = rcp_f((float)(hi - lo));
-            const LAS float* xc = xs + (t + 8) * 64 + c8;
-#pragma unroll
-            for (int q = 0; q < 8; ++q) dl[t * 65 + c8 + q] = sum[q] * inv - xc[q];
-        }
-        __syncthreads();
-        for (int u = F.tid; u < 96 * 8; u += 512) {
-            const int t = u >> 3, e8 = (u & 7) * 8;
-            float y[8];
-#pragma unroll
-            for (int q = 0; q < 8; ++q) y[q] = 0.f;
-            for (int c = 0; c < 64; ++c) {
-                const float d = dl[t * 65 + c];
-                const f32x4 w0 = *(const LAS f32x4*)(wl + c * 64 + e8), w1 = *(const LAS f32x4*)(wl + c * 64 + e8 + 4);
-#pragma unroll
-                for (int q = 0; q < 4; ++q) { y[q] += d * w0[q]; y[4 + q] += d * w1[q]; }
-            }
-            const f32x4 s0v = *(const f32x4*)(ps + g * 64 + e8), s1v = *(const f32x4*)(ps + g * 64 + e8 + 4);
-            u32x4 o; o.x = pk2(y[0] * s0v[0], y[1] * s0v[1]); o.y = pk2(y[2] * s0v[2], y[3] * s0v[3]); o.z = pk2(y[4] * s1v[0], y[5] * s1v[1]); o.w = pk2(y[6] * s1v[2], y[7] * s1v[3]);
-            *(u32x4*)(Y + (size_t)(r0 + t) * D + g * 64 + e8) = o;
-        }
-    }
-    __syncthreads();
 }
 
 struct EpiOdd {
@@ -1212,6 +1381,12 @@
         const int q = it - NA_LAT, ch = q / NH, h = q % NH, r0 = ch * 128;
         const int lane = tid_ & 63, fr = lane & 15, fq = lane >> 4;
         __syncthreads();
+        u32x4 wreg[4];
+        {
+            const bf16* Wb = (const bf16*)(a.ws + WS_SGUW) + ((size_t)j * NH + h) * 16384;
+#pragma unroll
+            for (int q = 0; q < 4; ++q) { const int i = tid_ + 512 * q; wreg[q] = *(const u32x4*)(Wb + (i >> 4) * 128 + (i & 15) * 8); }
+        }
         {
             const int s = tid_ >> 2, cq = tid_ & 3, row = r0 + s;
             const float s1 = ST[(size_t)row * 2], s2 = ST[(size_t)row * 2 + 1];
@@ -1232,20 +1407,21 @@
                 }
             }
         }
+#pragma unroll
+        for (int q = 0; q < 4; ++q) { const int i = tid_ + 512 * q, p = i >> 4, c16 = i & 15; *(LAS u32x4*)(L + 32768 + p * 256 + ((c16 ^ (p & 15)) << 4)) = wreg[q]; }
         __syncthreads();
         {
-            const bf16* Wb = (const bf16*)(a.ws + WS_SGUW) + ((size_t)j * NH + h) * 16384;
             f32x4 acc[8];
 #pragma unroll
             for (int pf = 0; pf < 8; ++pf) acc[pf] = (f32x4){0.f, 0.f, 0.f, 0.f};
 #pragma unroll
             for (int ks = 0; ks < 4; ++ks) {
                 const bf16x8 av = *(const LAS bf16x8*)(L + (wave * 16 + fr) * 256 + (((ks * 4 + fq) ^ fr) << 4));
-#pragma unroll
-                for (int pf = 0; pf < 8; ++pf) {
-                    const bf16x8 bw = *(const bf16x8*)(Wb + (pf * 16 + fr) * 128 + ks * 32 + fq * 8);
-                    acc[pf] = MFMA16(av, bw, acc[pf]);
-                }
+                bf16x8 bw[8];
+#pragma unroll
+                for (int pf = 0; pf < 8; ++pf) bw[pf] = *(const LAS bf16x8*)(L + 32768 + (pf * 16 + fr) * 256 + (((ks * 4 + fq) ^ fr) << 4));
+#pragma unroll
+                for (int pf = 0; pf < 8; ++pf) acc[pf] = MFMA16(av, bw[pf], acc[pf]);
             }
             const float* bs = a.in[I_SGUB] + ((size_t)j * NH + h) * 128;
 #pragma unroll
@@ -1294,9 +1470,9 @@
         case 2: { if ((l & 1) == 0) { EpiStore E{(bf16*)(ws + WS_P), (float*)(ws + WS_AG), PRE_OF(3 * l + 1)}; gemm_phase<7, EpiStore>(F, XS, (const bf16*)(ws + WS_EVIN + (size_t)e * EVIN_SZ), D, P_EVEN_PAD, E); }
                   else { EpiOdd EO{(bf16*)(ws + WS_P), (float*)(ws + WS_ZR), (float*)(ws + WS_ZI), (float*)(ws + WS_CTL + CTL_ST_OFF) + (size_t)e * M * 2, PRE_OF(3 * l + 1)};
                          gemm_phase<8, EpiOdd>(F, XS, (const bf16*)(ws + WS_ODIN + (size_t)e * ODIN_SZ), D, 2048, EO); } } break;
-        case 3: if ((l & 1) == 0) phase_dn_prep(F, e); else phase_odd_mix(F, e); break;
-        case 4: if ((l & 1) == 0) phase_dn_scan(F, e); else phase_odd_fc(F); break;
-        case 5: if ((l & 1) == 0) phase_dn_fin(F, e); break;
+        case 3: if ((l & 1) == 0) { phase_dn_prep(F, e); if (F.G == 256) pool_items(F, e, 128, 2); } else phase_odd_mix(F, e); break;
+        case 4: if ((l & 1) == 0) { phase_dn_scan(F, e); pool_items(F, e, (F.G > 96) ? 48 : 0, 1 << 20); } else phase_odd_fc(F); break;
+        case 5: if ((l & 1) == 0) phase_dn_fin(F, e, F.grp); break;
         case 6: { EpiRes E{X, mod, l, 5, 1.0f, XS, ssb + (size_t)(3 * l + 2) * M, a.in[I_F2N] + l * D, l, 2}; gemm_phase<4, EpiRes>(F, Y, (const bf16*)(ws + ((l & 1) ? WS_ODOUT : WS_EVOUT) + (size_t)e * SQ_SZ), D, D, E); } break;
         case 7: { EpiUp E{HH, PRE_OF(3 * l + 2)}; gemm_phase<11, EpiUp>(F, XS, (const bf16*)(ws + WS_WUP + (size_t)(l * 2 + 1) * WUP_SZ), D, NUP, E); } break;
         case 8: { const bool last = (l == DEPTH - 1);
@@ -1325,6 +1501,7 @@
     unsigned* ctl = (unsigned*)(ws0 + WS_CTL);
     if (F.tid == 0) __hip_atomic_store(ctl + CW_GXCC + F.vcu, xb_xcc_id() + 1u, __ATOMIC_RELAXED, __HIP_MEMORY_SCOPE_AGENT);
     F.grp = false;
+    unsigned gb_gen = 0u;
     for (int ph = ph_lo; ph < ph_hi; ++ph) {
         { const CAS Args* a2 = ap; asm volatile("" : "+s"(a2)); F.a = a2; }
         { int t_ = threadIdx.x; asm volatile("" : "+v"(t_)); F.tid = t_; F.lane = t_ & 63; F.wave = __builtin_amdgcn_readfirstlane(t_ >> 6); }
@@ -1332,8 +1509,8 @@
         run_phase(F, ph);
         if (ph + 1 >= ph_hi) break;
         bool local = false;
-        if (ph >= 2 && ph < N_PHASES - 1) { const int st = (ph - 2) % STEPS; local = (st == 0 || st == 1 || st >= 6); }
-        if (local && F.grp) group_barrier(ctl, F.vcu >> 3);
+        if (ph >= 2 && ph < N_PHASES - 1) { const int st = (ph - 2) % STEPS, l_ = (ph - 2) / STEPS; local = (st == 0 || st == 1 || st >= 6 || (st == 5 && (l_ & 1) == 0)); }
+        if (local && F.grp) group_barrier(ctl, F.vcu >> 3, ph + 2 >= N_PHASES, ++gb_gen);
         else xcd_barrier(bar);
         if (ph == 0 && multi && F.G == 256) {
             unsigned ok = 1u;
@@ -1354,9 +1531,8 @@
         grid = cus;
     }
     if (grid < 0) return;
-    (void)hipMemsetAsync((char*)d_ws + WS_CTL, 0, CTL_BYTES, stream);
-    (void)hipMemsetAsync((char*)d_ws + WS_MOD, 0, (size_t)4 * 3 * 9216 * 4, stream);
-    (void)hipMemsetAsync((char*)d_ws + WS_BIAS, 0, (size_t)12 * 3 * NBMAX * 4, stream);
+    static_assert(WS_MOD == WS_CTL + CTL_BYTES && WS_BIAS == WS_MOD + (size_t)4 * 3 * 9216 * 4 && WS_BIAS + (size_t)12 * 3 * NBMAX * 4 <= 2 * MiB, "zeroed block layout");
+    (void)hipMemsetAsync((char*)d_ws + WS_CTL, 0, WS_BIAS + (size_t)12 * 3 * NBMAX * 4 - WS_CTL, stream);
     Args a{};
     for (int i = 0; i < 31; ++i) a.in[i] = (const float*)d_in[i];
     a.out = (float*)d_out; a.ws = (unsigned char*)d_ws;
```

Measured after the change: 1.698 ms. -8.9%, faster.
